# Kernel tuning notes

Hardware: AMD Instinct MI355X
Metric: run time of the kernel (lower is better)

The kernel has to match this reference:

```python
"""Hybrid diffusion / flow-matching backbone: 2 layers of one trunk over latent tokens with an un-noised context prefix.

Inputs:  x (BATCH, SEQ, D_MODEL) noisy latent tokens on a flattened grid (row = t // GRID_W, col = t % GRID_W)
         c (BATCH, D_MODEL) per-sample conditioning vector, ctx (BATCH, CTX_LEN, D_MODEL) context tokens,
         c_ctx (D_MODEL,) learned constant conditioning for context tokens, plus all weights.
Output:  (BATCH, SEQ, D_MODEL) latent stream after the final RMSNorm.
Even layers: bidirectional multi-scale retention (chunkwise) + multi-head latent attention as parallel head groups.
Odd layers:  multi-scale centred pooling mixer. Every layer ends with a gated ConvFFN. adaLN-style modulation.
"""
import jax, jax.numpy as jnp
from jax import lax
import numpy as np

D_MODEL = 2048
BATCH = 4
SEQ = 2048
DEPTH = 2

GRID_W = 64
CTX_LEN = 256
HEAD_DIM = 128
RET_HEADS = D_MODEL // (2 * HEAD_DIM)
RET_DK = HEAD_DIM
RET_DV = HEAD_DIM
RET_CHUNK = 128
MLA_HEADS = D_MODEL // (2 * HEAD_DIM)
MLA_DN = HEAD_DIM
MLA_DR = 64
MLA_DV = HEAD_DIM
MLA_Q_RANK = D_MODEL // 4
MLA_KV_RANK = D_MODEL // 8
MLA_SCALE = (MLA_DN + MLA_DR) ** -0.5
Q_BLOCK = 128
RET_W = RET_HEADS * RET_DK
RET_VW = RET_HEADS * RET_DV
IN_SPLITS = [RET_W, 2 * RET_W, 2 * RET_W + RET_VW, 2 * RET_W + 2 * RET_VW,
             2 * RET_W + 2 * RET_VW + MLA_Q_RANK, 2 * RET_W + 2 * RET_VW + MLA_Q_RANK + MLA_KV_RANK]
IN_COLS = 2 * RET_W + 2 * RET_VW + MLA_Q_RANK + MLA_KV_RANK + MLA_DR
MIX_W = RET_VW + MLA_HEADS * MLA_DV
POOL_WINDOWS = (2, 4, 8, 16)
POOL_G = D_MODEL // len(POOL_WINDOWS)
FFN_DIM = ((8 * D_MODEL // 3 + 255) // 256) * 256
ROPE_BASE = 10000.0
EPS = 1e-6


def rmsnorm(x, g):
    x32 = x.astype(jnp.float32)
    y = x32 * lax.rsqrt(jnp.mean(x32 * x32, axis=-1, keepdims=True) + EPS)
    return (y * g).astype(x.dtype)


def modulate(h, shift, scale):
    return h * (1.0 + scale) + shift


def ada_mod(cvec, w, b):
    m = jax.nn.silu(cvec) @ w + b
    return jnp.split(m, 6, axis=-1)


def axial_rope(rows, dim):
    row = jnp.broadcast_to(jnp.arange(rows, dtype=jnp.float32)[:, None], (rows, GRID_W)).reshape(-1)
    col = jnp.broadcast_to(jnp.arange(GRID_W, dtype=jnp.float32)[None, :], (rows, GRID_W)).reshape(-1)
    n_freq = dim // 4
    inv = ROPE_BASE ** (-jnp.arange(n_freq, dtype=jnp.float32) / n_freq)
    ang = jnp.concatenate([row[:, None] * inv, col[:, None] * inv], axis=-1)
    return jnp.cos(ang), jnp.sin(ang)


def apply_rope(x, cos, sin):
    if x.ndim == 4:
        cos, sin = cos[:, None, :], sin[:, None, :]
    half = x.shape[-1] // 2
    x1, x2 = x[..., :half], x[..., half:]
    return jnp.concatenate([x1 * cos - x2 * sin, x1 * sin + x2 * cos], axis=-1).astype(x.dtype)


def retention_scan(q, k, v, log_g, s0, strict):
    B, L, H, _ = q.shape
    n = L // RET_CHUNK

    def chunks(a):
        return a.reshape(B, n, RET_CHUNK, H, a.shape[-1]).transpose(1, 0, 3, 2, 4)

    idx = jnp.arange(RET_CHUNK, dtype=jnp.float32)
    diff = idx[:, None] - idx[None, :]
    mask = (diff > 0) if strict else (diff >= 0)
    decay_in = jnp.where(mask, jnp.exp(jnp.where(mask, diff, 0.0) * log_g[:, None, None]), 0.0)
    q_dec = jnp.exp((idx + 1.0) * log_g[:, None])[..., None]
    k_dec = jnp.exp((RET_CHUNK - 1.0 - idx) * log_g[:, None])[..., None]
    c_dec = jnp.exp(RET_CHUNK * log_g)[:, None, None]

    def step(s, qkv):
        qc, kc, vc = qkv
        inner = jnp.einsum('bhnd,bhmd->bhnm', qc, kc) * decay_in
        o = jnp.einsum('bhnm,bhme->bhne', inner, vc) + jnp.einsum('bhnd,bhde->bhne', qc * q_dec, s)
        s = s * c_dec + jnp.einsum('bhmd,bhme->bhde', kc * k_dec, vc)
        return s, o

    s, o = lax.scan(step, s0, (chunks(q), chunks(k), chunks(v)))
    return s, o.transpose(1, 0, 3, 2, 4).reshape(B, L, H, v.shape[-1])


def bidir_retention(rc, rl, log_f, log_b):
    qc, kc, vc = rc
    ql, kl, vl = rl
    fl = lambda a: jnp.flip(a, axis=1)
    s0 = jnp.zeros((qc.shape[0], RET_HEADS, RET_DK, RET_DV), jnp.float32)
    s_cf, o_cf = retention_scan(qc, kc, vc, log_f, s0, False)
    s_cb, o_cb = retention_scan(fl(qc), fl(kc), fl(vc), log_b, s0, True)
    _, o_lf = retention_scan(ql, kl, vl, log_f, s_cf, False)
    _, o_lb = retention_scan(fl(ql), fl(kl), fl(vl), log_b, s_cb, True)
    return o_cf + fl(o_cb), o_lf + fl(o_lb)


def mla_attention(qn, qr, kn, kr, v):
    B, Lq, H, _ = qn.shape
    nb = Lq // Q_BLOCK

    def to_blocks(a):
        return a.reshape(B, nb, Q_BLOCK, H, a.shape[-1]).swapaxes(0, 1)

    def one_block(qb):
        qn_b, qr_b = qb
        s = jnp.einsum('bqhd,bkhd->bhqk', qn_b, kn) + jnp.einsum('bqhd,bkd->bhqk', qr_b, kr)
        p = jax.nn.softmax(s.astype(jnp.float32) * MLA_SCALE, axis=-1).astype(v.dtype)
        return jnp.einsum('bhqk,bkhd->bqhd', p, v)

    o = lax.map(one_block, (to_blocks(qn), to_blocks(qr)))
    return o.swapaxes(0, 1).reshape(B, Lq, H, v.shape[-1])


def retention_mla_mixer(h_ctx, h_lat, rope_ret, rope_mla, w_in, q_norm_g, w_uq, kv_norm_g, w_ukv,
                        decay_f, decay_b, w_out, with_ctx):
    def project(h, rope_r, rope_m):
        B, L, _ = h.shape
        z = h @ w_in
        rq, rk, rv, rg, cq, ckv, kr = jnp.split(z, IN_SPLITS, axis=-1)
        rq = rq.reshape(B, L, RET_HEADS, RET_DK)
        rk = rk.reshape(B, L, RET_HEADS, RET_DK)
        rv = rv.reshape(B, L, RET_HEADS, RET_DV)
        q = (rmsnorm(cq, q_norm_g) @ w_uq).reshape(B, L, MLA_HEADS, MLA_DN + MLA_DR)
        kv = (rmsnorm(ckv, kv_norm_g) @ w_ukv).reshape(B, L, MLA_HEADS, MLA_DN + MLA_DV)
        qn, qr = q[..., :MLA_DN], q[..., MLA_DN:]
        kn, v = kv[..., :MLA_DN], kv[..., MLA_DN:]
        if rope_r is not None:
            rq, rk = apply_rope(rq, *rope_r), apply_rope(rk, *rope_r)
            qr, kr = apply_rope(qr, *rope_m), apply_rope(kr, *rope_m)
        ret = (rq.astype(jnp.float32), (rk * RET_DK ** -0.5).astype(jnp.float32), rv.astype(jnp.float32))
        return ret, rg, (qn, qr, kn, kr, v)

    ret_c, g_c, mla_c = project(h_ctx, None, None)
    ret_l, g_l, mla_l = project(h_lat, rope_ret, rope_mla)
    log_f = jax.nn.log_sigmoid(decay_f.astype(jnp.float32))
    log_b = jax.nn.log_sigmoid(decay_b.astype(jnp.float32))
    o_ret_c, o_ret_l = bidir_retention(ret_c, ret_l, log_f, log_b)

    def finish(o_ret, gate, o_mla, dtype):
        B, L = o_ret.shape[:2]
        o_ret = o_ret * lax.rsqrt(jnp.mean(o_ret * o_ret, axis=-1, keepdims=True) + EPS)
        o_ret = o_ret.astype(dtype).reshape(B, L, RET_VW) * jax.nn.silu(gate)
        return jnp.concatenate([o_ret, o_mla.reshape(B, L, MLA_HEADS * MLA_DV)], axis=-1) @ w_out

    qn_c, qr_c, kn_c, kr_c, v_c = mla_c
    qn_l, qr_l, kn_l, kr_l, v_l = mla_l
    o_mla_l = mla_attention(qn_l, qr_l, jnp.concatenate([kn_c, kn_l], axis=1),
                            jnp.concatenate([kr_c, kr_l], axis=1), jnp.concatenate([v_c, v_l], axis=1))
    y_lat = finish(o_ret_l, g_l, o_mla_l, h_lat.dtype)
    y_ctx = None
    if with_ctx:
        o_mla_c = mla_attention(qn_c, qr_c, kn_c, kr_c, v_c)
        y_ctx = finish(o_ret_c, g_c, o_mla_c, h_ctx.dtype)
    return y_ctx, y_lat


def multiscale_pool(h, w_pool, scale):
    B, L, D = h.shape
    hf = h.astype(jnp.float32)
    cs = jnp.concatenate([jnp.zeros((B, 1, D), jnp.float32), jnp.cumsum(hf, axis=1)], axis=1)
    t = jnp.arange(L)
    groups = []
    for gi, w in enumerate(POOL_WINDOWS):
        sl = slice(gi * POOL_G, (gi + 1) * POOL_G)
        lo = jnp.clip(t - w // 2, 0, L)
        hi = jnp.clip(t - w // 2 + w, 0, L)
        cnt = (hi - lo).astype(jnp.float32)[:, None]
        groups.append((cs[:, hi, sl] - cs[:, lo, sl]) / cnt - hf[:, :, sl])
    p = jnp.stack(groups, axis=2).astype(h.dtype)
    y = jnp.einsum('blgc,gcd->blgd', p, w_pool).reshape(B, L, D)
    return y * scale


def conv_ffn(h, w_up, conv_w, conv_b, w_down):
    u = h @ w_up
    up = jnp.pad(u, ((0, 0), (1, 1), (0, 0)))
    u = up[:, :-2] * conv_w[0] + up[:, 1:-1] * conv_w[1] + up[:, 2:] * conv_w[2] + conv_b
    a, g = jnp.split(u, 2, axis=-1)
    return (jax.nn.silu(g) * a) @ w_down


def setup_inputs(seed: int = 0) -> dict:
    key = jax.random.key(seed)
    ks = jax.random.split(key, 24)
    n_even = (DEPTH + 1) // 2
    n_odd = DEPTH // 2
    nrm = lambda k, s, sc: jax.random.normal(k, s, jnp.float32) * sc
    base_logit = jnp.asarray(np.log(2.0 ** (5 + np.arange(RET_HEADS)) - 1.0).astype(np.float32))
    return {
        "x": nrm(ks[0], (BATCH, SEQ, D_MODEL), 1.0),
        "c": nrm(ks[1], (BATCH, D_MODEL), 1.0),
        "ctx": nrm(ks[2], (BATCH, CTX_LEN, D_MODEL), 1.0),
        "c_ctx": nrm(ks[3], (D_MODEL,), 1.0),
        "ada_w": nrm(ks[4], (DEPTH, D_MODEL, 6 * D_MODEL), 0.02),
        "ada_b": nrm(ks[5], (DEPTH, 6 * D_MODEL), 0.01),
        "norm1_g": 1.0 + nrm(ks[6], (DEPTH, D_MODEL), 0.02),
        "norm2_g": 1.0 + nrm(ks[7], (DEPTH, D_MODEL), 0.02),
        "ffn_w_up": nrm(ks[8], (DEPTH, D_MODEL, 2 * FFN_DIM), D_MODEL ** -0.5),
        "ffn_conv_w": nrm(ks[9], (DEPTH, 3, 2 * FFN_DIM), 3 ** -0.5),
        "ffn_conv_b": nrm(ks[10], (DEPTH, 2 * FFN_DIM), 0.01),
        "ffn_w_down": nrm(ks[11], (DEPTH, FFN_DIM, D_MODEL), FFN_DIM ** -0.5),
        "mix_w_in": nrm(ks[12], (n_even, D_MODEL, IN_COLS), D_MODEL ** -0.5),
        "mla_q_norm_g": 1.0 + nrm(ks[13], (n_even, MLA_Q_RANK), 0.02),
        "mla_w_uq": nrm(ks[14], (n_even, MLA_Q_RANK, MLA_HEADS * (MLA_DN + MLA_DR)), MLA_Q_RANK ** -0.5),
        "mla_kv_norm_g": 1.0 + nrm(ks[15], (n_even, MLA_KV_RANK), 0.02),
        "mla_w_ukv": nrm(ks[16], (n_even, MLA_KV_RANK, MLA_HEADS * (MLA_DN + MLA_DV)), MLA_KV_RANK ** -0.5),
        "ret_decay_f": base_logit + nrm(ks[17], (n_even, RET_HEADS), 0.1),
        "ret_decay_b": base_logit + nrm(ks[18], (n_even, RET_HEADS), 0.1),
        "mix_w_out": nrm(ks[19], (n_even, MIX_W, D_MODEL), MIX_W ** -0.5),
        "pool_w": nrm(ks[20], (n_odd, len(POOL_WINDOWS), POOL_G, POOL_G), POOL_G ** -0.5),
        "pool_scale": 1.0 + nrm(ks[21], (n_odd, D_MODEL), 0.1),
        "final_g": 1.0 + nrm(ks[22], (D_MODEL,), 0.02),
    }


def reference(x, c, ctx, c_ctx, ada_w, ada_b, norm1_g, norm2_g, ffn_w_up, ffn_conv_w, ffn_conv_b, ffn_w_down,
              mix_w_in, mla_q_norm_g, mla_w_uq, mla_kv_norm_g, mla_w_ukv, ret_decay_f, ret_decay_b, mix_w_out,
              pool_w, pool_scale, final_g):
    rows = x.shape[1] // GRID_W
    rope_ret = axial_rope(rows, RET_DK)
    rope_mla = axial_rope(rows, MLA_DR)
    x_lat, x_ctx = x, ctx
    for l in range(DEPTH):
        j = l // 2
        with_ctx = l < DEPTH - 1
        sh1, sc1, g1, sh2, sc2, g2 = [m[:, None, :] for m in ada_mod(c, ada_w[l], ada_b[l])]
        h_lat = modulate(rmsnorm(x_lat, norm1_g[l]), sh1, sc1)
        if l % 2 == 0 or with_ctx:
            csh1, csc1, cg1, csh2, csc2, cg2 = ada_mod(c_ctx, ada_w[l], ada_b[l])
            h_ctx = modulate(rmsnorm(x_ctx, norm1_g[l]), csh1, csc1)
        if l % 2 == 0:
            o_ctx, o_lat = retention_mla_mixer(h_ctx, h_lat, rope_ret, rope_mla, mix_w_in[j], mla_q_norm_g[j],
                                               mla_w_uq[j], mla_kv_norm_g[j], mla_w_ukv[j], ret_decay_f[j],
                                               ret_decay_b[j], mix_w_out[j], with_ctx)
        else:
            o_lat = multiscale_pool(h_lat, pool_w[j], pool_scale[j])
            o_ctx = multiscale_pool(h_ctx, pool_w[j], pool_scale[j]) if with_ctx else None
        x_lat = x_lat + g1 * o_lat
        x_lat = x_lat + g2 * conv_ffn(modulate(rmsnorm(x_lat, norm2_g[l]), sh2, sc2),
                                      ffn_w_up[l], ffn_conv_w[l], ffn_conv_b[l], ffn_w_down[l])
        if with_ctx:
            x_ctx = x_ctx + cg1 * o_ctx
            x_ctx = x_ctx + cg2 * conv_ffn(modulate(rmsnorm(x_ctx, norm2_g[l]), csh2, csc2),
                                          ffn_w_up[l], ffn_conv_w[l], ffn_conv_b[l], ffn_w_down[l])
    return rmsnorm(x_lat, final_g)
```

## Files before the change

### kernel.hip

```cpp
#include <hip/hip_runtime.h>
#include <cstdio>
#include <cstdint>

#define GAS __attribute__((address_space(1)))
#define LAS __attribute__((address_space(3)))
typedef unsigned short bf16_t;
typedef short bf16x8 __attribute__((ext_vector_type(8)));
typedef short s16x4 __attribute__((ext_vector_type(4)));
typedef float f32x2 __attribute__((ext_vector_type(2)));
typedef float f32x4 __attribute__((ext_vector_type(4)));
typedef float f32x16 __attribute__((ext_vector_type(16)));
typedef unsigned u32x2 __attribute__((ext_vector_type(2)));
typedef unsigned u32x4 __attribute__((ext_vector_type(4)));

constexpr int DM = 2048, NB = 4, SEQ = 2048, CTX = 256, NH = 8, HD = 128;
constexpr int MLAT = NB * SEQ;
constexpr int MCTX = NB * CTX;
constexpr int MALL = MLAT + MCTX;
constexpr int NKEY = CTX + SEQ;
constexpr int FF = 5632, FF2 = 11264;
constexpr int INC = 4928, INP = 5120;
constexpr int QRANK = 512, KVRANK = 256, DR = 64;
constexpr int NADA = 6 * DM;
constexpr float EPS = 1e-6f;
constexpr int NCHUNK = 18;

constexpr size_t MiB = 1u << 20;
constexpr size_t WS_CTL = 0;
constexpr size_t WS_ADA = 1 * MiB;
constexpr size_t WS_RT128 = 2 * MiB;
constexpr size_t WS_RT64 = 3 * MiB;
constexpr size_t WS_RSTDQ = 3 * MiB + 512 * 1024;
constexpr size_t WS_RSTDKV = WS_RSTDQ + 64 * 1024;
constexpr size_t WS_RSTDX = WS_RSTDKV + 64 * 1024;
constexpr size_t WS_WIN = 4 * MiB;
constexpr size_t WS_WUQ = 24 * MiB;
constexpr size_t WS_WUKV = 26 * MiB;
constexpr size_t WS_WPOOL = 27 * MiB;
constexpr size_t WS_WOUT = 29 * MiB;
constexpr size_t WS_WUP = 37 * MiB;
constexpr size_t WS_WDN = 125 * MiB;
constexpr size_t WS_H = 169 * MiB;
constexpr size_t WS_RQ = 205 * MiB;
constexpr size_t WS_RK = 221 * MiB;
constexpr size_t WS_RV = 239 * MiB;
constexpr size_t WS_RG = 257 * MiB;
constexpr size_t WS_CQ = 273 * MiB;
constexpr size_t WS_CKV = 281 * MiB;
constexpr size_t WS_QN = 286 * MiB;
constexpr size_t WS_QR = 302 * MiB;
constexpr size_t WS_KN = 310 * MiB;
constexpr size_t WS_KR = 328 * MiB;
constexpr size_t WS_VC = 330 * MiB;
constexpr size_t WS_KVB = 348 * MiB;
constexpr size_t WS_ST = 420 * MiB;
constexpr size_t WS_MIX = 452 * MiB;
constexpr size_t WS_ACT = 484 * MiB;
constexpr size_t WS_Z = 572 * MiB;
constexpr size_t WS_Z3 = WS_Z + 48 * MiB;
constexpr size_t WS_SLOTS = 578 * MiB;
constexpr size_t WS_XB = 592 * MiB;
constexpr size_t WS_END = 752 * MiB;

constexpr int LDS_BYTES = 147456;

__device__ __forceinline__ unsigned f2bf(float f) { unsigned u = __builtin_bit_cast(unsigned, f); return (u + 0x7fffu + ((u >> 16) & 1u)) >> 16; }
__device__ __forceinline__ unsigned pk2(float lo, float hi) { return f2bf(lo) | (f2bf(hi) << 16); }
__device__ __forceinline__ float bf2f(unsigned short h) { return __builtin_bit_cast(float, (unsigned)h << 16); }
__device__ __forceinline__ float bflo(unsigned w) { return __builtin_bit_cast(float, w << 16); }
__device__ __forceinline__ float bfhi(unsigned w) { return __builtin_bit_cast(float, w & 0xffff0000u); }
__device__ __forceinline__ unsigned cvtpk(float lo, float hi) { unsigned r; asm volatile("v_cvt_pk_bf16_f32 %0, %1, %2" : "=v"(r) : "v"(lo), "v"(hi)); return r; }
__device__ __forceinline__ f32x4 ldbf4(const bf16_t* p) { const u32x2 w = *(const u32x2*)p; return (f32x4){bflo(w.x), bfhi(w.x), bflo(w.y), bfhi(w.y)}; }
__device__ __forceinline__ void stbf4(bf16_t* p, f32x4 v) { u32x2 w; w.x = cvtpk(v.x, v.y); w.y = cvtpk(v.z, v.w); *(u32x2*)p = w; }
__device__ __forceinline__ float wave_sum(float v) {
#pragma unroll
    for (int o = 1; o < 64; o <<= 1) v += __shfl_xor(v, o);
    return v;
}
__device__ __forceinline__ float silu_f(float v) { return v * __builtin_amdgcn_rcpf(1.f + __builtin_amdgcn_exp2f(v * -1.4426950408889634f)); }
__device__ __forceinline__ void sincos_acc(float x, float& s, float& c) {
    const double xd = (double)x; const double kq = __builtin_rint(xd * 0.63661977236758134308);
    const double r = (xd - kq * 1.57079632679489655800) - kq * 6.12323399573676603587e-17; const int q = ((int)kq) & 3;
    const double r2 = r * r;
    const double sp = r * (1.0 + r2 * (-1.0 / 6 + r2 * (1.0 / 120 + r2 * (-1.0 / 5040 + r2 * (1.0 / 362880 + r2 * (-1.0 / 39916800 + r2 * (1.0 / 6227020800.0)))))));
    const double cp = 1.0 + r2 * (-0.5 + r2 * (1.0 / 24 + r2 * (-1.0 / 720 + r2 * (1.0 / 40320 + r2 * (-1.0 / 3628800 + r2 * (1.0 / 479001600.0 + r2 * (-1.0 / 87178291200.0)))))));
    double sd, cd;
    if (q == 0) { sd = sp; cd = cp; } else if (q == 1) { sd = cp; cd = -sp; } else if (q == 2) { sd = -sp; cd = -cp; } else { sd = -cp; cd = sp; }
    s = (float)sd; c = (float)cd;
}

namespace pg8 {
constexpr int BM = 256, BK = 64, HALF = 128, HTB = HALF * BK * 2, STAGE_BYTES = 8 * HTB, NXCD = 8, WGM = 8;
__host__ __device__ __forceinline__ int lds_byte(int r, int c) { const int st = (r >> 4) * 2 + (c >> 5), rr = r & 15, cc = c & 31, ob = rr * 64 + cc * 2; return st * 1024 + (ob ^ (((ob >> 9) & 1) << 5)); }
__host__ __device__ __forceinline__ void stage_rc(int b, int& R, int& C) { const int st = b / 1024, sb = b % 1024, swz = sb ^ (((sb >> 9) & 1) << 5); R = (st >> 1) * 16 + swz / 64; C = (st & 1) * 32 + (swz % 64) / 2; }
__host__ __device__ __forceinline__ int perm32(int rho) { const int n = rho >> 4, i = rho & 15; return 8 * (i >> 2) + 4 * n + (i & 3); }

struct Unit { int pm, pn, g; };
struct Gemm { const bf16_t* A; const bf16_t* Bt; int K, lda, ldb; size_t a_g, b_g; };

struct TileOrder {
    int nM, nN, nwg, G, c;
    __device__ void init(int nM_, int nN_, int nG_, int G_, int c_) { nM = nM_; nN = nN_; nwg = nM_ * nN_ * nG_; G = G_; c = c_; }
    __device__ bool next(int i, Unit& u) const {
        const long L = (long)i * G + c; if (L >= nwg) return false;
        int wgid = (int)L; { const int q = nwg / NXCD, r = nwg % NXCD, xcd = wgid % NXCD, off = wgid / NXCD; wgid = (xcd < r ? xcd * (q + 1) : r * (q + 1) + (xcd - r) * q) + off; }
        const int per_g = nM * nN; u.g = wgid / per_g; const int w = wgid % per_g;
        const int nig = WGM * nN, gid = w / nig, fm = gid * WGM, gsz = (nM - fm) < WGM ? (nM - fm) : WGM;
        u.pm = fm + ((w % nig) % gsz); u.pn = (w % nig) / gsz; return true;
    }
};

struct EpiF32 {
    static constexpr bool PERM = false, AFTER_DRAIN = false, APERM = false;
    float* C; int ldc;
    __device__ __forceinline__ void operator()(const f32x4 (&acc)[2][2][4][2], const Unit& u, int wr, int wc, int fr, int fq) const {
        const int row0 = u.pm * BM + wr * 64 + fr, col0 = u.pn * BM + wc * 32 + 4 * fq;
#pragma unroll
        for (int ai = 0; ai < 2; ++ai)
#pragma unroll
            for (int m = 0; m < 4; ++m) { float* rowp = C + (size_t)(row0 + ai * HALF + m * 16) * ldc + col0;
#pragma unroll
                for (int bj = 0; bj < 2; ++bj)
#pragma unroll
                    for (int n = 0; n < 2; ++n) *(f32x4*)(rowp + bj * HALF + n * 16) = acc[ai][bj][m][n]; }
    }
};
struct EpiBf16 {
    static constexpr bool PERM = true, AFTER_DRAIN = false, APERM = false;
    bf16_t* O; int ldc;
    __device__ __forceinline__ void operator()(const f32x4 (&acc)[2][2][4][2], const Unit& u, int wr, int wc, int fr, int fq) const {
        const int row0 = u.pm * BM + wr * 64 + fr, col0 = u.pn * BM + wc * 32 + 8 * fq;
#pragma unroll
        for (int ai = 0; ai < 2; ++ai)
#pragma unroll
            for (int m = 0; m < 4; ++m) { bf16_t* rowp = O + (size_t)(row0 + ai * HALF + m * 16) * ldc + col0;
#pragma unroll
                for (int bj = 0; bj < 2; ++bj) { const f32x4 v0 = acc[ai][bj][m][0], v1 = acc[ai][bj][m][1];
                    u32x4 w; w.x = cvtpk(v0[0], v0[1]); w.y = cvtpk(v0[2], v0[3]); w.z = cvtpk(v1[0], v1[1]); w.w = cvtpk(v1[2], v1[3]);
                    *(u32x4*)(rowp + bj * HALF) = w; } }
    }
};
struct EpiResid {
    static constexpr bool PERM = true, AFTER_DRAIN = false, APERM = false;
    const bf16_t* base; bf16_t* out; const float* gate; const float* cscale; int gcols; float* ssq;
    __device__ __forceinline__ void operator()(const f32x4 (&acc)[2][2][4][2], const Unit& u, int wr, int wc, int fr, int fq) const {
        const int row0 = u.pm * BM + wr * 64 + fr, col0 = u.g * gcols + u.pn * BM + wc * 32 + 8 * fq;
        const float* gv = gate + (size_t)(u.pm >> 3) * NADA + col0;
        f32x4 gg[2][2];
#pragma unroll
        for (int bj = 0; bj < 2; ++bj)
#pragma unroll
            for (int n = 0; n < 2; ++n) { gg[bj][n] = *(const f32x4*)(gv + bj * HALF + n * 4); if (cscale) gg[bj][n] *= *(const f32x4*)(cscale + col0 + bj * HALF + n * 4); }
        u32x4 bsr[2][4][2];
#pragma unroll
        for (int ai = 0; ai < 2; ++ai)
#pragma unroll
            for (int m = 0; m < 4; ++m)
#pragma unroll
                for (int bj = 0; bj < 2; ++bj) bsr[ai][m][bj] = *(const u32x4*)(base + (size_t)(row0 + ai * HALF + m * 16) * DM + col0 + bj * HALF);
#pragma unroll
        for (int ai = 0; ai < 2; ++ai)
#pragma unroll
            for (int m = 0; m < 4; ++m) { const size_t off = (size_t)(row0 + ai * HALF + m * 16) * DM + col0; float sq = 0.f;
#pragma unroll
                for (int bj = 0; bj < 2; ++bj) { const u32x4 w = bsr[ai][m][bj];
                    const f32x4 o0 = (f32x4){bflo(w.x), bfhi(w.x), bflo(w.y), bfhi(w.y)} + gg[bj][0] * acc[ai][bj][m][0];
                    const f32x4 o1 = (f32x4){bflo(w.z), bfhi(w.z), bflo(w.w), bfhi(w.w)} + gg[bj][1] * acc[ai][bj][m][1];
                    sq += ((o0.x * o0.x + o0.y * o0.y) + (o0.z * o0.z + o0.w * o0.w)) + ((o1.x * o1.x + o1.y * o1.y) + (o1.z * o1.z + o1.w * o1.w));
                    u32x4 ov; ov.x = cvtpk(o0.x, o0.y); ov.y = cvtpk(o0.z, o0.w); ov.z = cvtpk(o1.x, o1.y); ov.w = cvtpk(o1.z, o1.w);
                    *(u32x4*)(out + off + bj * HALF) = ov; }
                if (ssq) { sq += __shfl_xor(sq, 16); sq += __shfl_xor(sq, 32); if (fq == 0) atomicAdd(ssq + row0 + ai * HALF + m * 16, sq); } }
    }
};

struct EpiSplit1 {
    static constexpr bool PERM = true, AFTER_DRAIN = false, APERM = false;
    unsigned char* ws;
    __device__ __forceinline__ void operator()(const f32x4 (&acc)[2][2][4][2], const Unit& u, int wr, int wc, int fr, int fq) const {
        const int pn = u.pn, pm = u.pm; const bool lat = pm < 32;
        const int b = lat ? (pm >> 3) : (pm - 32); const int t0 = lat ? ((pm & 7) * 256) : 0;
        const int rloc0 = wr * 64 + fr, j8 = wc * 32 + fq * 8;
        if (pn < 8) {
            const bool isk = pn >= 4; if (!isk && !lat) return;
            const float ksc = isk ? 0.08838834764831845f : 1.0f;
            f32x4 cs[2][4][2];
#pragma unroll
            for (int ai = 0; ai < 2; ++ai)
#pragma unroll
                for (int m = 0; m < 4; ++m) { const int tt = t0 + rloc0 + ai * HALF + m * 16;
                    cs[ai][m][0] = (f32x4){1.f, 0.f, 1.f, 0.f}; cs[ai][m][1] = (f32x4){1.f, 0.f, 1.f, 0.f};
                    if (lat) { const f32x4* rt = (const f32x4*)(ws + WS_RT128) + ((tt * 64 + (j8 >> 1)) >> 1); cs[ai][m][0] = rt[0]; cs[ai][m][1] = rt[1]; } }
#pragma unroll
            for (int ai = 0; ai < 2; ++ai)
#pragma unroll
                for (int m = 0; m < 4; ++m) { const int tt = t0 + rloc0 + ai * HALF + m * 16;
                    const f32x4 c0 = cs[ai][m][0], c1 = cs[ai][m][1];
#pragma unroll
                    for (int bj = 0; bj < 2; ++bj) { const int h = 2 * (pn & 3) + bj; const f32x4 v0 = acc[ai][bj][m][0], v1 = acc[ai][bj][m][1];
                        u32x4 w;
                        w.x = cvtpk((v0.x * c0.x - v0.y * c0.y) * ksc, (v0.x * c0.y + v0.y * c0.x) * ksc); w.y = cvtpk((v0.z * c0.z - v0.w * c0.w) * ksc, (v0.z * c0.w + v0.w * c0.z) * ksc);
                        w.z = cvtpk((v1.x * c1.x - v1.y * c1.y) * ksc, (v1.x * c1.y + v1.y * c1.x) * ksc); w.w = cvtpk((v1.z * c1.z - v1.w * c1.w) * ksc, (v1.z * c1.w + v1.w * c1.z) * ksc);
                        bf16_t* dst = isk ? (bf16_t*)(ws + WS_RK) + ((size_t)(b * NH + h) * NKEY + (lat ? CTX + tt : tt)) * HD + j8 : (bf16_t*)(ws + WS_RQ) + ((size_t)(b * NH + h) * SEQ + tt) * HD + j8;
                        *(u32x4*)dst = w; } }
        } else if (pn < 12) {
#pragma unroll
            for (int ai = 0; ai < 2; ++ai)
#pragma unroll
                for (int m = 0; m < 4; ++m) { const int tt = t0 + rloc0 + ai * HALF + m * 16;
#pragma unroll
                    for (int bj = 0; bj < 2; ++bj) { const int h = 2 * (pn - 8) + bj; const f32x4 v0 = acc[ai][bj][m][0], v1 = acc[ai][bj][m][1];
                        u32x4 w; w.x = cvtpk(v0.x, v0.y); w.y = cvtpk(v0.z, v0.w); w.z = cvtpk(v1.x, v1.y); w.w = cvtpk(v1.z, v1.w);
                        *(u32x4*)((bf16_t*)(ws + WS_RV) + ((size_t)(b * NH + h) * NKEY + (lat ? CTX + tt : tt)) * HD + j8) = w; } }
        } else if (pn < 18) {
            if (!lat) return;
            const bool isg = pn < 16; float* ssq = (float*)(ws + WS_RSTDQ);
#pragma unroll
            for (int ai = 0; ai < 2; ++ai)
#pragma unroll
                for (int m = 0; m < 4; ++m) { const int row = pm * 256 + rloc0 + ai * HALF + m * 16; float s = 0.f;
#pragma unroll
                    for (int bj = 0; bj < 2; ++bj) { const f32x4 v0 = acc[ai][bj][m][0], v1 = acc[ai][bj][m][1];
                        u32x4 w; w.x = cvtpk(v0.x, v0.y); w.y = cvtpk(v0.z, v0.w); w.z = cvtpk(v1.x, v1.y); w.w = cvtpk(v1.z, v1.w);
                        s += (v0.x * v0.x + v0.y * v0.y) + (v0.z * v0.z + v0.w * v0.w) + (v1.x * v1.x + v1.y * v1.y) + (v1.z * v1.z + v1.w * v1.w);
                        bf16_t* dst = isg ? (bf16_t*)(ws + WS_RG) + (size_t)row * 1024 + (pn - 12) * 256 + bj * HALF + j8 : (bf16_t*)(ws + WS_CQ) + (size_t)row * QRANK + (pn - 16) * 256 + bj * HALF + j8;
                        *(u32x4*)dst = w; }
                    if (!isg) { s += __shfl_xor(s, 16); s += __shfl_xor(s, 32); if (fq == 0) atomicAdd(ssq + row, s); } }
        } else if (pn == 18) {
            float* ssq = (float*)(ws + WS_RSTDKV);
#pragma unroll
            for (int ai = 0; ai < 2; ++ai)
#pragma unroll
                for (int m = 0; m < 4; ++m) { const int row = pm * 256 + rloc0 + ai * HALF + m * 16; float s = 0.f;
#pragma unroll
                    for (int bj = 0; bj < 2; ++bj) { const f32x4 v0 = acc[ai][bj][m][0], v1 = acc[ai][bj][m][1];
                        u32x4 w; w.x = cvtpk(v0.x, v0.y); w.y = cvtpk(v0.z, v0.w); w.z = cvtpk(v1.x, v1.y); w.w = cvtpk(v1.z, v1.w);
                        s += (v0.x * v0.x + v0.y * v0.y) + (v0.z * v0.z + v0.w * v0.w) + (v1.x * v1.x + v1.y * v1.y) + (v1.z * v1.z + v1.w * v1.w);
                        *(u32x4*)((bf16_t*)(ws + WS_CKV) + (size_t)row * KVRANK + bj * HALF + j8) = w; }
                    s += __shfl_xor(s, 16); s += __shfl_xor(s, 32); if (fq == 0) atomicAdd(ssq + row, s); }
        } else {
            if (wc >= 2) return;
#pragma unroll
            for (int ai = 0; ai < 2; ++ai)
#pragma unroll
                for (int m = 0; m < 4; ++m) { const int tt = t0 + rloc0 + ai * HALF + m * 16;
                    f32x4 c0 = {1.f, 0.f, 1.f, 0.f}, c1 = {1.f, 0.f, 1.f, 0.f};
                    if (lat) { const f32x4* rt = (const f32x4*)(ws + WS_RT64) + ((tt * 32 + (j8 >> 1)) >> 1); c0 = rt[0]; c1 = rt[1]; }
                    const f32x4 v0 = acc[ai][0][m][0], v1 = acc[ai][0][m][1];
                    u32x4 w;
                    w.x = cvtpk(v0.x * c0.x - v0.y * c0.y, v0.x * c0.y + v0.y * c0.x); w.y = cvtpk(v0.z * c0.z - v0.w * c0.w, v0.z * c0.w + v0.w * c0.z);
                    w.z = cvtpk(v1.x * c1.x - v1.y * c1.y, v1.x * c1.y + v1.y * c1.x); w.w = cvtpk(v1.z * c1.z - v1.w * c1.w, v1.z * c1.w + v1.w * c1.z);
                    *(u32x4*)((bf16_t*)(ws + WS_KR) + ((size_t)b * NKEY + (lat ? CTX + tt : tt)) * DR + j8) = w; }
        }
    }
};
struct EpiLowRank {
    static constexpr bool PERM = true, AFTER_DRAIN = false, APERM = false;
    unsigned char* ws; int mode;
    __device__ __forceinline__ void operator()(const f32x4 (&acc)[2][2][4][2], const Unit& u, int wr, int wc, int fr, int fq) const {
        const int pn = u.pn, pm = u.pm; const bool lat = pm < 32;
        const int b = lat ? (pm >> 3) : (pm - 32); const int t0 = lat ? ((pm & 7) * 256) : 0;
        const int rloc0 = wr * 64 + fr, j8 = wc * 32 + fq * 8;
        const float* ssq = (const float*)(ws + (mode == 0 ? WS_RSTDQ : WS_RSTDKV)); const float invn = mode == 0 ? 1.0f / QRANK : 1.0f / KVRANK;
#pragma unroll
        for (int ai = 0; ai < 2; ++ai)
#pragma unroll
            for (int m = 0; m < 4; ++m) { const int rl = rloc0 + ai * HALF + m * 16, tt = t0 + rl; const float rs = 1.0f / sqrtf(ssq[pm * 256 + rl] * invn + EPS);
                if (mode == 0 && pn >= 4) {
#pragma unroll
                    for (int bj = 0; bj < 2; ++bj) { const int o = 256 * (pn - 4) + HALF * bj + j8, h = o >> 6, jj = o & 63;
                        const f32x4* rt = (const f32x4*)(ws + WS_RT64) + ((tt * 32 + (jj >> 1)) >> 1); const f32x4 c0 = rt[0], c1 = rt[1];
                        const f32x4 v0 = acc[ai][bj][m][0] * rs, v1 = acc[ai][bj][m][1] * rs;
                        u32x4 w;
                        w.x = cvtpk(v0.x * c0.x - v0.y * c0.y, v0.x * c0.y + v0.y * c0.x); w.y = cvtpk(v0.z * c0.z - v0.w * c0.w, v0.z * c0.w + v0.w * c0.z);
                        w.z = cvtpk(v1.x * c1.x - v1.y * c1.y, v1.x * c1.y + v1.y * c1.x); w.w = cvtpk(v1.z * c1.z - v1.w * c1.w, v1.z * c1.w + v1.w * c1.z);
                        *(u32x4*)((bf16_t*)(ws + WS_QR) + ((size_t)(b * NH + h) * SEQ + tt) * DR + jj) = w; }
                } else {
#pragma unroll
                    for (int bj = 0; bj < 2; ++bj) { const int h = 2 * (pn & 3) + bj; const f32x4 v0 = acc[ai][bj][m][0] * rs, v1 = acc[ai][bj][m][1] * rs;
                        u32x4 w; w.x = cvtpk(v0.x, v0.y); w.y = cvtpk(v0.z, v0.w); w.z = cvtpk(v1.x, v1.y); w.w = cvtpk(v1.z, v1.w);
                        bf16_t* dst = mode == 0 ? (bf16_t*)(ws + WS_QN) + ((size_t)(b * NH + h) * SEQ + tt) * HD + j8
                                                : (bf16_t*)(ws + (pn < 4 ? WS_KN : WS_VC)) + ((size_t)(b * NH + h) * NKEY + (lat ? CTX + tt : tt)) * HD + j8;
                        *(u32x4*)dst = w; } }
            }
    }
};

__device__ __forceinline__ float dpp_shr1(float x) { return __builtin_bit_cast(float, __builtin_amdgcn_update_dpp(0, __builtin_bit_cast(int, x), 0x111, 0xf, 0xf, true)); }
__device__ __forceinline__ float dpp_shl1(float x) { return __builtin_bit_cast(float, __builtin_amdgcn_update_dpp(0, __builtin_bit_cast(int, x), 0x101, 0xf, 0xf, true)); }
__device__ __forceinline__ float dpp_ror1(float x) { return __builtin_bit_cast(float, __builtin_amdgcn_update_dpp(0, __builtin_bit_cast(int, x), 0x121, 0xf, 0xf, false)); }
__device__ __forceinline__ float dpp_ror15(float x) { return __builtin_bit_cast(float, __builtin_amdgcn_update_dpp(0, __builtin_bit_cast(int, x), 0x12f, 0xf, 0xf, false)); }
__device__ __forceinline__ float dpp_shr1_old(float o, float x) { const int oi = __builtin_bit_cast(int, o), xi = __builtin_bit_cast(int, x); return __builtin_bit_cast(float, __builtin_amdgcn_update_dpp(oi, xi, 0x111, 0xf, 0xf, false)); }
__device__ __forceinline__ float dpp_shl1_old(float o, float x) { const int oi = __builtin_bit_cast(int, o), xi = __builtin_bit_cast(int, x); return __builtin_bit_cast(float, __builtin_amdgcn_update_dpp(oi, xi, 0x101, 0xf, 0xf, false)); }
struct EpiConv {
    static constexpr bool PERM = true, AFTER_DRAIN = false, APERM = true;
    const float* cw; const float* cb; bf16_t* act; float* halo; LAS float* ex;
    __device__ __forceinline__ void operator()(const f32x4 (&acc)[2][2][4][2], const Unit& u, int wr, int wc, int fr, int fq) const {
        const int wid = wr * 4 + wc;
        LAS float* mine = ex + wid * 256;
        if (fr == 0) {
#pragma unroll
            for (int ai = 0; ai < 2; ++ai)
#pragma unroll
                for (int bj = 0; bj < 2; ++bj)
#pragma unroll
                    for (int n = 0; n < 2; ++n) *(LAS f32x4*)(mine + (ai * 2 + 0) * 64 + (bj * 2 + n) * 16 + fq * 4) = acc[ai][bj][0][n]; }
        if (fr == 15) {
#pragma unroll
            for (int ai = 0; ai < 2; ++ai)
#pragma unroll
                for (int bj = 0; bj < 2; ++bj)
#pragma unroll
                    for (int n = 0; n < 2; ++n) *(LAS f32x4*)(mine + (ai * 2 + 1) * 64 + (bj * 2 + n) * 16 + fq * 4) = acc[ai][bj][3][n]; }
        if (wr == 0 && fr == 0) { float* hp = halo + (size_t)(u.pm * 4) * FF2 + u.pn * 256 + wc * 32 + fq * 8;
#pragma unroll
            for (int bj = 0; bj < 2; ++bj)
#pragma unroll
                for (int n = 0; n < 2; ++n) { *(f32x4*)(hp + bj * HALF + n * 4) = acc[0][bj][0][n]; *(f32x4*)(hp + FF2 + bj * HALF + n * 4) = acc[0][bj][1][n]; } }
        if (wr == 1 && fr == 15) { float* hp = halo + (size_t)(u.pm * 4 + 2) * FF2 + u.pn * 256 + wc * 32 + fq * 8;
#pragma unroll
            for (int bj = 0; bj < 2; ++bj)
#pragma unroll
                for (int n = 0; n < 2; ++n) { *(f32x4*)(hp + bj * HALF + n * 4) = acc[1][bj][2][n]; *(f32x4*)(hp + FF2 + bj * HALF + n * 4) = acc[1][bj][3][n]; } }
        const int f0 = u.pn * 128 + wc * 32 + fq * 8;
        f32x4 W0[2][2], W1[2][2], W2[2][2], BB[2][2];
#pragma unroll
        for (int n = 0; n < 2; ++n)
#pragma unroll
            for (int bj = 0; bj < 2; ++bj) { const float* p = cw + bj * FF + f0 + 4 * n; W0[n][bj] = *(const f32x4*)p; W1[n][bj] = *(const f32x4*)(p + FF2); W2[n][bj] = *(const f32x4*)(p + 2 * FF2); BB[n][bj] = *(const f32x4*)(cb + bj * FF + f0 + 4 * n); }
        asm volatile("s_waitcnt lgkmcnt(0)" ::: "memory"); __builtin_amdgcn_s_barrier(); asm volatile("" ::: "memory");
        const LAS float* theirs = ex + (wid ^ 4) * 256;
        const int row0 = u.pm * BM + wr * 64 + 4 * fr;
#pragma unroll
        for (int ai = 0; ai < 2; ++ai) {
            f32x4 vpe[2][2], vne[2][2];
#pragma unroll
            for (int n = 0; n < 2; ++n)
#pragma unroll
                for (int bj = 0; bj < 2; ++bj) {
                    const bool hasp = (wr == 1) || (ai == 1); const int slotp = (wr == 1) ? (ai * 2 + 1) : 1;
                    const bool hasn = (wr == 0) || (ai == 0); const int slotn = (wr == 0) ? (ai * 2) : 2;
                    const f32x4 bp = hasp ? *(const LAS f32x4*)(theirs + slotp * 64 + (bj * 2 + n) * 16 + fq * 4) : (f32x4){0.f, 0.f, 0.f, 0.f};
                    const f32x4 bn = hasn ? *(const LAS f32x4*)(theirs + slotn * 64 + (bj * 2 + n) * 16 + fq * 4) : (f32x4){0.f, 0.f, 0.f, 0.f};
#pragma unroll
                    for (int j = 0; j < 4; ++j) { const float lastv = acc[ai][bj][3][n][j], firstv = acc[ai][bj][0][n][j];
                        vpe[n][bj][j] = dpp_shr1_old(bp[j], lastv); vne[n][bj][j] = dpp_shl1_old(bn[j], firstv); } }
#pragma unroll
            for (int m = 0; m < 4; ++m) {
                u32x4 w;
#pragma unroll
                for (int n = 0; n < 2; ++n) {
                    f32x4 up[2];
#pragma unroll
                    for (int bj = 0; bj < 2; ++bj) { const f32x4 v = acc[ai][bj][m][n];
                        const f32x4 vp = (m > 0) ? acc[ai][bj][m > 0 ? m - 1 : 0][n] : vpe[n][bj];
                        const f32x4 vn = (m < 3) ? acc[ai][bj][m < 3 ? m + 1 : 3][n] : vne[n][bj];
                        up[bj] = BB[n][bj] + W1[n][bj] * v + W0[n][bj] * vp + W2[n][bj] * vn; }
                    const f32x4 a = up[0], gt = up[1];
                    const unsigned lo = cvtpk(a.x * silu_f(gt.x), a.y * silu_f(gt.y)), hi = cvtpk(a.z * silu_f(gt.z), a.w * silu_f(gt.w));
                    if (n == 0) { w.x = lo; w.y = hi; } else { w.z = lo; w.w = hi; } }
                *(u32x4*)(act + (size_t)(row0 + ai * HALF + m) * FF + f0) = w; }
        }
    }
};

struct EpiResidNorm {
    static constexpr bool PERM = true, AFTER_DRAIN = true, APERM = false;
    const float* base; const bf16_t* baseb; bf16_t* xout; const float* gate; const float* cscale; int gcols;
    const float* nw; const float* msh; const float* msc; bf16_t* hout; float* fout;
    float* slots; unsigned* cnt;
    __device__ __forceinline__ void fused(f32x4 (&acc)[2][2][4][2], const Unit& u, int wr, int wc, int fr, int fq, LAS unsigned char* lds, int wid, int lane) const {
        LAS float* P = (LAS float*)lds; LAS float* S = (LAS float*)(lds + 4096); LAS unsigned* flag = (LAS unsigned*)(lds + 4096 + 1024);
        const int rl0 = wr * 64 + fr, row0 = u.pm * BM + rl0, col0 = u.g * gcols + u.pn * BM + wc * 32 + 8 * fq;
        const int b = u.pm >> 3, tile = (u.g * gcols) / 256 + u.pn, tid = wid * 64 + lane;
        {   const float* gv = gate + (size_t)b * NADA + col0;
            f32x4 gg[2][2];
#pragma unroll
            for (int bj = 0; bj < 2; ++bj)
#pragma unroll
                for (int n = 0; n < 2; ++n) { gg[bj][n] = *(const f32x4*)(gv + bj * HALF + n * 4); if (cscale) gg[bj][n] *= *(const f32x4*)(cscale + col0 + bj * HALF + n * 4); }
#pragma unroll
            for (int ai = 0; ai < 2; ++ai) {
                if (baseb) {
                    u32x4 bsr[4][2];
#pragma unroll
                    for (int m = 0; m < 4; ++m)
#pragma unroll
                        for (int bj = 0; bj < 2; ++bj) bsr[m][bj] = *(const u32x4*)(baseb + (size_t)(row0 + ai * HALF + m * 16) * DM + col0 + bj * HALF);
#pragma unroll
                    for (int m = 0; m < 4; ++m) { const size_t off = (size_t)(row0 + ai * HALF + m * 16) * DM + col0; float sq = 0.f;
#pragma unroll
                        for (int bj = 0; bj < 2; ++bj) { const u32x4 w = bsr[m][bj];
                            const f32x4 o0 = (f32x4){bflo(w.x), bfhi(w.x), bflo(w.y), bfhi(w.y)} + gg[bj][0] * acc[ai][bj][m][0];
                            const f32x4 o1 = (f32x4){bflo(w.z), bfhi(w.z), bflo(w.w), bfhi(w.w)} + gg[bj][1] * acc[ai][bj][m][1];
                            sq += ((o0.x * o0.x + o0.y * o0.y) + (o0.z * o0.z + o0.w * o0.w)) + ((o1.x * o1.x + o1.y * o1.y) + (o1.z * o1.z + o1.w * o1.w));
                            acc[ai][bj][m][0] = o0; acc[ai][bj][m][1] = o1;
                            if (xout) { u32x4 ov; ov.x = cvtpk(o0.x, o0.y); ov.y = cvtpk(o0.z, o0.w); ov.z = cvtpk(o1.x, o1.y); ov.w = cvtpk(o1.z, o1.w); *(u32x4*)(xout + off + bj * HALF) = ov; } }
                        sq += __shfl_xor(sq, 16); sq += __shfl_xor(sq, 32);
                        if (fq == 0) P[(rl0 + ai * HALF + m * 16) * 4 + wc] = sq; }
                } else {
                    f32x4 bsf[4][2][2];
#pragma unroll
                    for (int m = 0; m < 4; ++m)
#pragma unroll
                        for (int bj = 0; bj < 2; ++bj)
#pragma unroll
                            for (int n = 0; n < 2; ++n) bsf[m][bj][n] = *(const f32x4*)(base + (size_t)(row0 + ai * HALF + m * 16) * DM + col0 + bj * HALF + n * 4);
#pragma unroll
                    for (int m = 0; m < 4; ++m) { const size_t off = (size_t)(row0 + ai * HALF + m * 16) * DM + col0; float sq = 0.f;
#pragma unroll
                        for (int bj = 0; bj < 2; ++bj)
#pragma unroll
                            for (int n = 0; n < 2; ++n) { const f32x4 o = bsf[m][bj][n] + gg[bj][n] * acc[ai][bj][m][n];
                                sq += (o.x * o.x + o.y * o.y) + (o.z * o.z + o.w * o.w); acc[ai][bj][m][n] = o;
                                if (xout) stbf4(xout + off + bj * HALF + n * 4, o); }
                        sq += __shfl_xor(sq, 16); sq += __shfl_xor(sq, 32);
                        if (fq == 0) P[(rl0 + ai * HALF + m * 16) * 4 + wc] = sq; }
                }
                asm volatile("" ::: "memory");
            }
        }
        asm volatile("s_waitcnt lgkmcnt(0)" ::: "memory"); __builtin_amdgcn_s_barrier(); asm volatile("" ::: "memory");
        if (tid < 256) { const float tot = (P[tid * 4 + 0] + P[tid * 4 + 1]) + (P[tid * 4 + 2] + P[tid * 4 + 3]);
            __hip_atomic_store(slots + (size_t)(u.pm * BM + tid) * 8 + tile, tot, __ATOMIC_RELAXED, __HIP_MEMORY_SCOPE_AGENT); }
        asm volatile("s_waitcnt vmcnt(0)" ::: "memory");
        if (wid < 4 && lane == 0) __hip_atomic_fetch_add(cnt + 64 * u.pm, 1u, __ATOMIC_RELAXED, __HIP_MEMORY_SCOPE_AGENT);
        if (wid == 0) {
            unsigned spins = 0;
            while ((unsigned)__builtin_amdgcn_readfirstlane(__hip_atomic_load(cnt + 64 * u.pm, __ATOMIC_RELAXED, __HIP_MEMORY_SCOPE_AGENT)) < 32u) { __builtin_amdgcn_s_sleep(2); if (++spins > (1u << 20)) break; }
            __builtin_amdgcn_fence(__ATOMIC_ACQUIRE, "agent");
            if (lane == 0) flag[0] = 1u;
        }
        asm volatile("s_waitcnt vmcnt(0) lgkmcnt(0)" ::: "memory"); __builtin_amdgcn_s_barrier(); asm volatile("" ::: "memory");
        if (tid < 256) { const float* sl = slots + (size_t)(u.pm * BM + tid) * 8; float tot = 0.f;
#pragma unroll
            for (int t = 0; t < 8; ++t) tot += __hip_atomic_load(sl + t, __ATOMIC_RELAXED, __HIP_MEMORY_SCOPE_AGENT);
            S[tid] = 1.0f / sqrtf(tot * (1.0f / DM) + EPS); }
        asm volatile("s_waitcnt lgkmcnt(0)" ::: "memory"); __builtin_amdgcn_s_barrier(); asm volatile("" ::: "memory");
        f32x4 ma[2][2], mb[2][2];
#pragma unroll
        for (int bj = 0; bj < 2; ++bj)
#pragma unroll
            for (int n = 0; n < 2; ++n) { const int c = col0 + bj * HALF + n * 4; ma[bj][n] = *(const f32x4*)(nw + c); mb[bj][n] = (f32x4){0.f, 0.f, 0.f, 0.f};
                if (msc) { ma[bj][n] *= (*(const f32x4*)(msc + (size_t)b * NADA + c) + 1.0f); mb[bj][n] = *(const f32x4*)(msh + (size_t)b * NADA + c); } }
#pragma unroll
        for (int ai = 0; ai < 2; ++ai)
#pragma unroll
            for (int m = 0; m < 4; ++m) { const float rs = S[rl0 + ai * HALF + m * 16]; const size_t off = (size_t)(row0 + ai * HALF + m * 16) * DM + col0;
#pragma unroll
                for (int bj = 0; bj < 2; ++bj) { const f32x4 y0 = (acc[ai][bj][m][0] * rs) * ma[bj][0] + mb[bj][0], y1 = (acc[ai][bj][m][1] * rs) * ma[bj][1] + mb[bj][1];
                    if (hout) { u32x4 w; w.x = cvtpk(y0.x, y0.y); w.y = cvtpk(y0.z, y0.w); w.z = cvtpk(y1.x, y1.y); w.w = cvtpk(y1.z, y1.w); *(u32x4*)(hout + off + bj * HALF) = w; }
                    else { *(f32x4*)(fout + off + bj * HALF) = y0; *(f32x4*)(fout + off + bj * HALF + 4) = y1; } } }
    }
};

template <class Epi, bool ALIGN_EPI>
__device__ __forceinline__ void gemm_phase(LAS unsigned char* lds, const Gemm g, const TileOrder& S, const Epi& E, const int tid) {
    const int wid = __builtin_amdgcn_readfirstlane(tid >> 6), lane = tid & 63, wr = wid >> 2, wc = wid & 3, fr = lane & 15, fq = lane >> 4;
    const int K = g.K, nt = K / BK;
    unsigned voffA[2], voffB[2];
#pragma unroll
    for (int i = 0; i < 2; ++i) { int R, C; stage_rc(wid * 2048 + i * 1024 + lane * 16, R, C); const int Rb = Epi::PERM ? ((R & ~31) + perm32(R & 31)) : R;
        const int Ra = Epi::APERM ? ((R & ~63) + 4 * (R & 15) + ((R >> 4) & 3)) : R;
        voffA[i] = (unsigned)(Ra * g.lda + C) * 2u; voffB[i] = (unsigned)(Rb * g.ldb + C) * 2u; }
    const size_t kstep = (size_t)(BK * 2);
    const size_t hstepA = (size_t)HALF * g.lda * 2, hstepB = (size_t)HALF * g.ldb * 2;
    const unsigned ldsw = (unsigned)wid * 2048u, ldsbase = (unsigned)__builtin_amdgcn_readfirstlane((int)(unsigned)(uintptr_t)lds);
    const int aoff = lds_byte(wr * 64 + fr, fq * 8), boff = lds_byte(wc * 32 + fr, fq * 8);
#define PG8_SA(b, h) (((b) * 2 + (h)) * HTB)
#define PG8_SB(b, h) ((4 + (b) * 2 + (h)) * HTB)
#define PG8_STAGE(bufoff, gbase, voff) do { const char* gb_ = (const char*)(gbase); const char* gb1_ = gb_ - 1024; const unsigned m0v_ = ldsbase + (unsigned)(bufoff) + ldsw; \
          \
        asm volatile("s_mov_b32 m0, %0\n\ts_nop 0\n\tglobal_load_lds_dwordx4 %1, %3\n\tglobal_load_lds_dwordx4 %2, %4 offset:1024" \
                     :: "s"(m0v_), "v"((voff)[0]), "v"((voff)[1]), "s"(gb_), "s"(gb1_) : "memory", "m0"); } while (0)
#define PG8_LDA(dst, b, h) do { _Pragma("unroll") for (int m = 0; m < 4; ++m) _Pragma("unroll") for (int k = 0; k < 2; ++k) dst[m][k] = *(const LAS bf16x8*)(lds + PG8_SA(b, h) + aoff + m * 2048 + k * 1024); } while (0)
#define PG8_LDB(dst, b, h) do { _Pragma("unroll") for (int n = 0; n < 2; ++n) _Pragma("unroll") for (int k = 0; k < 2; ++k) dst[n][k] = *(const LAS bf16x8*)(lds + PG8_SB(b, h) + boff + n * 2048 + k * 1024); } while (0)
#define PG8_MMA(ai, bj, At, Bt) do { __builtin_amdgcn_s_setprio(1); _Pragma("unroll") for (int m = 0; m < 4; ++m) _Pragma("unroll") for (int n = 0; n < 2; ++n) _Pragma("unroll") for (int k = 0; k < 2; ++k) \
        acc[ai][bj][m][n] = __builtin_amdgcn_mfma_f32_16x16x32_bf16(Bt[n][k], At[m][k], acc[ai][bj][m][n], 0, 0, 0); __builtin_amdgcn_s_setprio(0); } while (0)
#define PG8_WAIT_V(n) asm volatile("s_waitcnt vmcnt(" #n ")" ::: "memory")
#define PG8_WAIT_VL8 asm volatile("s_waitcnt vmcnt(8) lgkmcnt(0)" ::: "memory")
#define PG8_WAIT_L(n) asm volatile("s_waitcnt lgkmcnt(" #n ")" ::: "memory")
#define PG8_BAR __builtin_amdgcn_s_barrier()
#define PG8_SCHED __builtin_amdgcn_sched_barrier(0)
    Unit cur, nxt; int ui = 0;
    if (!S.next(0, cur)) return;
    f32x4 acc[2][2][4][2];
#pragma unroll
    for (int a = 0; a < 2; ++a)
#pragma unroll
        for (int b = 0; b < 2; ++b)
#pragma unroll
            for (int m = 0; m < 4; ++m)
#pragma unroll
                for (int n = 0; n < 2; ++n) acc[a][b][m][n] = (f32x4){0.f, 0.f, 0.f, 0.f};
    bf16x8 At[4][2], B0[2][2], B1[2][2];
    const char* cA = (const char*)g.A + (size_t)cur.g * g.a_g + (size_t)cur.pm * 2 * hstepA; const char* cB = (const char*)g.Bt + (size_t)cur.g * g.b_g + (size_t)cur.pn * 2 * hstepB;
    PG8_STAGE(PG8_SB(0, 0), cB, voffB); PG8_STAGE(PG8_SB(0, 1), cB + hstepB, voffB); PG8_STAGE(PG8_SA(0, 0), cA, voffA); PG8_STAGE(PG8_SA(0, 1), cA + hstepA, voffA);
    if (wr == 1) PG8_BAR;
    PG8_WAIT_V(2); PG8_BAR;
    PG8_STAGE(PG8_SB(1, 0), cB + kstep, voffB); PG8_STAGE(PG8_SA(1, 0), cA + kstep, voffA); PG8_STAGE(PG8_SB(1, 1), cB + hstepB + kstep, voffB);
    PG8_WAIT_V(6); PG8_BAR;
    for (;;) {
        const bool has_next = S.next(ui + 1, nxt);
        const char* nA = has_next ? (const char*)g.A + (size_t)nxt.g * g.a_g + (size_t)nxt.pm * 2 * hstepA : cA;
        const char* nB = has_next ? (const char*)g.Bt + (size_t)nxt.g * g.b_g + (size_t)nxt.pn * 2 * hstepB : cB;
        for (int t = 0; t < nt; t += 2) {
            const bool last = (t == nt - 2);
            const char* a1 = cA + (size_t)(t + 1) * kstep;
            const char* a2 = last ? nA : cA + (size_t)(t + 2) * kstep; const char* b2 = last ? nB : cB + (size_t)(t + 2) * kstep;
            const char* a3 = a2 + kstep; const char* b3 = b2 + kstep;
            PG8_LDB(B0, 0, 0); PG8_LDB(B1, 0, 1); PG8_SCHED; PG8_LDA(At, 0, 0); PG8_STAGE(PG8_SA(1, 1), a1 + hstepA, voffA);
            PG8_WAIT_L(0); PG8_BAR; PG8_MMA(0, 0, At, B0); PG8_MMA(0, 1, At, B1); PG8_SCHED; PG8_WAIT_V(8); PG8_BAR; PG8_SCHED;
            PG8_STAGE(PG8_SA(0, 0), a2, voffA); PG8_SCHED; PG8_LDA(At, 0, 1); PG8_STAGE(PG8_SB(0, 0), b2, voffB); PG8_STAGE(PG8_SB(0, 1), b2 + hstepB, voffB);
            PG8_WAIT_L(0); PG8_BAR; PG8_MMA(1, 0, At, B0); PG8_MMA(1, 1, At, B1); PG8_SCHED; PG8_WAIT_V(8); PG8_BAR; PG8_SCHED;
            PG8_LDB(B0, 1, 0); PG8_LDB(B1, 1, 1); PG8_SCHED; PG8_LDA(At, 1, 0); PG8_STAGE(PG8_SA(0, 1), a2 + hstepA, voffA);
            PG8_WAIT_L(0); PG8_BAR; PG8_MMA(0, 0, At, B0); PG8_MMA(0, 1, At, B1); PG8_SCHED; PG8_WAIT_V(8); PG8_BAR; PG8_SCHED;
            PG8_STAGE(PG8_SA(1, 0), a3, voffA); PG8_SCHED; PG8_LDA(At, 1, 1); PG8_STAGE(PG8_SB(1, 0), b3, voffB); PG8_STAGE(PG8_SB(1, 1), b3 + hstepB, voffB);
            PG8_WAIT_L(0); PG8_BAR; PG8_MMA(1, 0, At, B0); PG8_MMA(1, 1, At, B1); PG8_SCHED; PG8_WAIT_V(8); PG8_BAR; PG8_SCHED;
        }
        if constexpr (ALIGN_EPI) { if (wr == 0) PG8_BAR; }
        if constexpr (!Epi::AFTER_DRAIN) E(acc, cur, wr, wc, fr, fq);
        if (!has_next) break;
#pragma unroll
        for (int a = 0; a < 2; ++a)
#pragma unroll
            for (int b = 0; b < 2; ++b)
#pragma unroll
                for (int m = 0; m < 4; ++m)
#pragma unroll
                    for (int n = 0; n < 2; ++n) acc[a][b][m][n] = (f32x4){0.f, 0.f, 0.f, 0.f};
        cur = nxt; cA = nA; cB = nB; ++ui;
        if constexpr (ALIGN_EPI) { if (wr == 1) PG8_BAR; }
    }
    PG8_WAIT_V(0);
    if constexpr (!ALIGN_EPI) { if (wr == 0) PG8_BAR; }
    PG8_BAR;
    if constexpr (Epi::AFTER_DRAIN) E.fused(acc, cur, wr, wc, fr, fq, lds, wid, lane);
#undef PG8_SA
#undef PG8_SB
#undef PG8_STAGE
#undef PG8_LDA
#undef PG8_LDB
#undef PG8_MMA
#undef PG8_WAIT_V
#undef PG8_WAIT_L
#undef PG8_WAIT_VL8
#undef PG8_BAR
#undef PG8_SCHED
}
__device__ __forceinline__ f32x4 pgp_y(const LAS char* Yb, const LAS float* rsd, const int j) {
    const u32x2 w = *(const LAS u32x2*)(Yb + j * 128); const float sc = rsd[j];
    return (f32x4){bflo(w.x) * sc, bfhi(w.x) * sc, bflo(w.y) * sc, bfhi(w.y) * sc};
}
}

namespace att {
constexpr int QBLK = 32, KVBLK = 64;
constexpr float SCALE = 0.072168783648703220f;
constexpr float THR = 8.f;
constexpr int SHM_V = 16384, SHM_KN = 16384, SHM_KR = 8192;
#define KSWZ(row, colB) ((row) * 256 + ((colB) ^ (((row) & 7) << 4)))
#define KRSWZ(row, colB) ((row) * 128 + ((colB) ^ (((row) & 7) << 4)))
#define SBAR() __builtin_amdgcn_sched_barrier(0)
#define LDS_BAR() asm volatile("s_waitcnt lgkmcnt(0)\n\ts_barrier" ::: "memory")
__device__ __forceinline__ int crow(int r, int hi) { return (r & 3) + 8 * (r >> 2) + 4 * hi; }
__device__ __forceinline__ void partialSM(f32x16& p0, f32x16& p1, float& m_reg, float& mn, float& alpha) {
  constexpr float C = SCALE * 1.4426950408889634f;
  float pmax = p0[0];
#pragma unroll
  for (int r = 1; r < 16; ++r) pmax = fmaxf(pmax, p0[r]);
#pragma unroll
  for (int r = 0; r < 16; ++r) pmax = fmaxf(pmax, p1[r]);
  { auto rr = __builtin_amdgcn_permlane32_swap(__float_as_uint(pmax), __float_as_uint(pmax), false, false);
    pmax = fmaxf(__uint_as_float(rr[0]), __uint_as_float(rr[1])); }
  if (__builtin_expect(__all(pmax - m_reg <= THR / SCALE), 1)) { mn = m_reg; alpha = 1.f; }
  else { mn = fmaxf(m_reg, pmax); alpha = __builtin_amdgcn_exp2f((m_reg - mn) * C); m_reg = mn; }
  float mnC = -mn * C;
#pragma unroll
  for (int r = 0; r < 16; ++r) p0[r] = fmaf(p0[r], C, mnC);
#pragma unroll
  for (int r = 0; r < 16; ++r) p1[r] = fmaf(p1[r], C, mnC);
#pragma unroll
  for (int r = 0; r < 16; ++r) p0[r] = __builtin_amdgcn_exp2f(p0[r]);
}
#define PK4(P, BASE, OUT) do { unsigned a0 = cvtpk(P[BASE + 0], P[BASE + 1]), a1 = cvtpk(P[BASE + 2], P[BASE + 3]);   \
    unsigned b0 = cvtpk(P[BASE + 4], P[BASE + 5]), b1 = cvtpk(P[BASE + 6], P[BASE + 7]);                              \
    auto r0 = __builtin_amdgcn_permlane32_swap(a0, b0, false, false); auto r1 = __builtin_amdgcn_permlane32_swap(a1, b1, false, false); \
    u32x4 w = {r0[0], r1[0], r0[1], r1[1]}; OUT = *reinterpret_cast<bf16x8*>(&w); } while (0)
__device__ __forceinline__ void finishSM(f32x16& p0, f32x16& p1, float alpha, float& l_reg, bf16x8& pa0, bf16x8& pa1, bf16x8& pa2, bf16x8& pa3) {
#pragma unroll
  for (int r = 0; r < 16; ++r) p1[r] = __builtin_amdgcn_exp2f(p1[r]);
  float ps = 0;
#pragma unroll
  for (int r = 0; r < 16; ++r) ps += p0[r];
#pragma unroll
  for (int r = 0; r < 16; ++r) ps += p1[r];
  { auto rr = __builtin_amdgcn_permlane32_swap(__float_as_uint(ps), __float_as_uint(ps), false, false);
    ps = __uint_as_float(rr[0]) + __uint_as_float(rr[1]); }
  l_reg = l_reg * alpha + ps;
  PK4(p0, 0, pa0); PK4(p0, 8, pa1); PK4(p1, 0, pa2); PK4(p1, 8, pa3);
}
__device__ __forceinline__ void qkt128(f32x16& p0, f32x16& p1, const char* Ks, const bf16x8* qr, int r32, int hi) {
#pragma unroll
  for (int d0 = 0; d0 < 8; ++d0) { int cb = (d0 * 16 + hi * 8) * 2;
    bf16x8 b0 = *reinterpret_cast<const bf16x8*>(Ks + KSWZ(r32, cb));
    bf16x8 b1 = *reinterpret_cast<const bf16x8*>(Ks + KSWZ(32 + r32, cb));
    p0 = __builtin_amdgcn_mfma_f32_32x32x16_bf16(b0, qr[d0], p0, 0, 0, 0);
    p1 = __builtin_amdgcn_mfma_f32_32x32x16_bf16(b1, qr[d0], p1, 0, 0, 0); }
}
__device__ __forceinline__ void qkt64(f32x16& p0, f32x16& p1, const char* Ks, const bf16x8* qr, int r32, int hi) {
#pragma unroll
  for (int d0 = 0; d0 < 4; ++d0) { int cb = (d0 * 16 + hi * 8) * 2;
    bf16x8 b0 = *reinterpret_cast<const bf16x8*>(Ks + KRSWZ(r32, cb));
    bf16x8 b1 = *reinterpret_cast<const bf16x8*>(Ks + KRSWZ(32 + r32, cb));
    p0 = __builtin_amdgcn_mfma_f32_32x32x16_bf16(b0, qr[d0], p0, 0, 0, 0);
    p1 = __builtin_amdgcn_mfma_f32_32x32x16_bf16(b1, qr[d0], p1, 0, 0, 0); }
}
__device__ __forceinline__ int v_st(int k, int c) { const int kk = (k & ~0xC) | ((k & 4) << 1) | ((k & 8) >> 1); return ((kk >> 3) * 4 + (c >> 5)) * 512 + ((kk & 7) * 32 + (c & 31)) * 2; }
__device__ __forceinline__ int v_rd_base(int lane) { return ((lane & 3) << 3) | (((lane >> 2) & 3) << 6) | (((lane >> 4) & 1) << 5) | (((lane >> 5) & 1) << 8); }
constexpr int v_rd_off(int d0, int ks, int half) { return d0 * 512 + ks * 4096 + half * 2048; }
template <int OFF> __device__ __forceinline__ s16x4 tr_read(int vb) {
  s16x4 r; asm volatile("ds_read_b64_tr_b16 %0, %1 offset:%2" : "=&v"(r) : "v"(vb), "i"(OFF) : "memory"); return r;
}
#define PKLH(L, H) (bf16x8){L[0], L[1], L[2], L[3], H[0], H[1], H[2], H[3]}
template <int D0> __device__ __forceinline__ void pv_one(f32x16& od, int vb, bf16x8 pa0, bf16x8 pa1, bf16x8 pa2, bf16x8 pa3) {
  const s16x4 l0 = tr_read<v_rd_off(D0, 0, 0)>(vb), h0 = tr_read<v_rd_off(D0, 0, 1)>(vb), l1 = tr_read<v_rd_off(D0, 1, 0)>(vb), h1 = tr_read<v_rd_off(D0, 1, 1)>(vb);
  const s16x4 l2 = tr_read<v_rd_off(D0, 2, 0)>(vb), h2 = tr_read<v_rd_off(D0, 2, 1)>(vb), l3 = tr_read<v_rd_off(D0, 3, 0)>(vb), h3 = tr_read<v_rd_off(D0, 3, 1)>(vb);
  asm volatile("s_waitcnt lgkmcnt(0)" ::: "memory"); SBAR();
  od = __builtin_amdgcn_mfma_f32_32x32x16_bf16(pa0, PKLH(l0, h0), od, 0, 0, 0);
  od = __builtin_amdgcn_mfma_f32_32x32x16_bf16(pa1, PKLH(l1, h1), od, 0, 0, 0);
  od = __builtin_amdgcn_mfma_f32_32x32x16_bf16(pa2, PKLH(l2, h2), od, 0, 0, 0);
  od = __builtin_amdgcn_mfma_f32_32x32x16_bf16(pa3, PKLH(l3, h3), od, 0, 0, 0);
}
__device__ __forceinline__ void pv_d0(f32x16* o, int vb, bf16x8 pa0, bf16x8 pa1, bf16x8 pa2, bf16x8 pa3) {
  pv_one<0>(o[0], vb, pa0, pa1, pa2, pa3); pv_one<1>(o[1], vb, pa0, pa1, pa2, pa3); pv_one<2>(o[2], vb, pa0, pa1, pa2, pa3); pv_one<3>(o[3], vb, pa0, pa1, pa2, pa3);
}

__device__ __forceinline__ void mla_body(const bf16_t* __restrict__ Qn, const bf16_t* __restrict__ Qr, const bf16_t* __restrict__ Kn, const bf16_t* __restrict__ Kr,
                                         const bf16_t* __restrict__ Vh, bf16_t* __restrict__ Ob, int ldo, int seq, char* lds, const int tid) {
  const int wid = tid >> 6, lane = tid & 63, r32 = lane & 31, hi = lane >> 5;
  char* V_lds = lds; char* K_lds = lds + 2 * SHM_V; char* R_lds = lds + 2 * SHM_V + 2 * SHM_KN;
  float* ws = (float*)(lds + 2 * SHM_V + 2 * SHM_KN + 2 * SHM_KR) + wid * 64; float* li_l = ws; float* al_l = ws + 32;
  float m_reg = -1e30f, l_reg = 0; f32x16 o[4] = {}; bf16x8 qr[12];
  { const bf16_t* Qw = Qn + (long)(wid * QBLK + r32) * 128 + hi * 8;
#pragma unroll
    for (int d0 = 0; d0 < 8; ++d0) qr[d0] = *reinterpret_cast<const bf16x8*>(Qw + d0 * 16);
    const bf16_t* Qw2 = Qr + (long)(wid * QBLK + r32) * 64 + hi * 8;
#pragma unroll
    for (int d0 = 0; d0 < 4; ++d0) qr[8 + d0] = *reinterpret_cast<const bf16x8*>(Qw2 + d0 * 16); }
  const int sr = tid >> 4, sc = (tid & 15) * 8, vst0 = v_st(sr, sc), vst1 = v_st(32 + sr, sc);
  const int rr = tid >> 3, rc = (tid & 7) * 8;
  const int vb0 = (int)(uintptr_t)V_lds + v_rd_base(lane);
  bf16x8 svs0, svs1, sks0, sks1, skr;
#define SLOAD(k0) do { svs0 = *reinterpret_cast<const bf16x8*>(&Vh[(long)((k0) + sr) * 128 + sc]); svs1 = *reinterpret_cast<const bf16x8*>(&Vh[(long)((k0) + 32 + sr) * 128 + sc]); \
    sks0 = *reinterpret_cast<const bf16x8*>(&Kn[(long)((k0) + sr) * 128 + sc]); sks1 = *reinterpret_cast<const bf16x8*>(&Kn[(long)((k0) + 32 + sr) * 128 + sc]); \
    skr = *reinterpret_cast<const bf16x8*>(&Kr[(long)((k0) + rr) * 64 + rc]); } while (0)
#define SWRITE(b) do { *(bf16x8*)(V_lds + (b) * SHM_V + vst0) = svs0; *(bf16x8*)(V_lds + (b) * SHM_V + vst1) = svs1; int kc = sc * 2;               \
    *(bf16x8*)(K_lds + (b) * SHM_KN + KSWZ(sr, kc)) = sks0; *(bf16x8*)(K_lds + (b) * SHM_KN + KSWZ(32 + sr, kc)) = sks1;                       \
    *(bf16x8*)(R_lds + (b) * SHM_KR + KRSWZ(rr, rc * 2)) = skr; } while (0)
#define RESC(a) do { if (__any((a) < 1.f)) { if (hi == 0) al_l[r32] = (a); asm volatile("s_waitcnt lgkmcnt(0)" ::: "memory"); \
    _Pragma("unroll") for (int d = 0; d < 4; ++d) _Pragma("unroll") for (int r = 0; r < 16; ++r) o[d][r] *= al_l[crow(r, hi)]; } } while (0)
  const int NT = seq / KVBLK;
  SLOAD(0); asm volatile("s_waitcnt vmcnt(0)" ::: "memory"); SWRITE(0); __syncthreads();
  for (int j = 0; j < NT; ++j) {
    const int buf = j & 1;
    if (j + 1 < NT) SLOAD((j + 1) * KVBLK);
    f32x16 p0 = {}, p1 = {}; float mn, al; bf16x8 pa0, pa1, pa2, pa3;
    qkt128(p0, p1, K_lds + buf * SHM_KN, qr, r32, hi); qkt64(p0, p1, R_lds + buf * SHM_KR, qr + 8, r32, hi);
    partialSM(p0, p1, m_reg, mn, al);
    RESC(al);
    finishSM(p0, p1, al, l_reg, pa0, pa1, pa2, pa3); SBAR();
    pv_d0(o, vb0 + buf * SHM_V, pa0, pa1, pa2, pa3);
    if (j + 1 < NT) { asm volatile("s_waitcnt vmcnt(0)" ::: "memory"); SWRITE(buf ^ 1); }
    __syncthreads();
  }
  if (hi == 0) li_l[r32] = l_reg; asm volatile("s_waitcnt lgkmcnt(0)" ::: "memory");
  float rli[16];
#pragma unroll
  for (int r = 0; r < 16; ++r) rli[r] = __builtin_amdgcn_rcpf(li_l[crow(r, hi)]);
  char* OT = lds + wid * 8704;
  { char* OTw = OT + (4 * hi) * 272 + r32 * 2; asm volatile("" : "+v"(OTw));
#pragma unroll
    for (int r = 0; r < 16; ++r) { const int rc = (r & 3) + 8 * (r >> 2);
#pragma unroll
      for (int d0 = 0; d0 < 4; ++d0) *(unsigned short*)(OTw + rc * 272 + d0 * 64) = (unsigned short)f2bf(o[d0][r] * rli[r]); } }
  asm volatile("s_waitcnt lgkmcnt(0)" ::: "memory");
  bf16_t* Ow = Ob + (long)(wid * QBLK) * ldo;
  { int ln = r32 + 32 * hi; asm volatile("" : "+v"(ln));
    const int rw = ln >> 4, ch = ln & 15;
#pragma unroll
    for (int i = 0; i < 8; ++i) { const int row = i * 4 + rw;
      *(u32x4*)(Ow + (long)row * ldo + ch * 8) = *(const u32x4*)(OT + row * 272 + ch * 16); } }
#undef SLOAD
#undef SWRITE
#undef RESC
}
}


#define XB_TMO      128
#define XB_XCNT(j)  (256  + 64 * (j))
#define XB_XSUB(j)  (1280 + 64 * (j))
#define XB_XGEN(j)  (2304 + 64 * (j))
#define XB_TOP      3328
#define XB_TOPGEN   3392
#define XCD_BAR_WORDS 3456
#define XB_SPIN_CAP (1u << 18)
__device__ __forceinline__ unsigned xb_ld(unsigned* p)              { return __hip_atomic_load(p, __ATOMIC_RELAXED, __HIP_MEMORY_SCOPE_AGENT); }
__device__ __forceinline__ unsigned xb_add(unsigned* p, unsigned v) { return __hip_atomic_fetch_add(p, v, __ATOMIC_RELAXED, __HIP_MEMORY_SCOPE_AGENT); }
__device__ __forceinline__ unsigned xb_xcc_id() { return (unsigned)__builtin_amdgcn_s_getreg((3 << 11) | 20) & 0xFu; }
#define XB_SPIN(cond, bar) do { unsigned _sp = 0; while (cond) { __builtin_amdgcn_s_sleep(1); \
    if ((++_sp & 255u) == 0u) { if (xb_ld(&(bar)[XB_TMO])) break; if (_sp > XB_SPIN_CAP) { atomicAdd(&(bar)[XB_TMO], 1u); break; } } } } while (0)
struct XcdBarrier { unsigned* bar; unsigned x; volatile LAS unsigned* st; };
__device__ __forceinline__ XcdBarrier xcd_barrier_post(unsigned* bar, volatile LAS unsigned* st) {
    XcdBarrier b; b.bar = bar; b.x = xb_xcc_id(); b.st = st;
    if (threadIdx.x == 0) (void)xb_add(&bar[XB_XCNT(b.x)], 1u);
    return b;
}
__device__ __forceinline__ void xcd_barrier_complete(unsigned* bar, unsigned x, unsigned& nloc, unsigned& nx) {
    const unsigned G = gridDim.x * gridDim.y * gridDim.z;
    unsigned sum, cnt, mine, sp = 0u;
    for (;;) {
        sum = 0u; cnt = 0u; mine = 0u;
#pragma unroll
        for (unsigned j = 0; j < 16; ++j) { const unsigned c = xb_ld(&bar[XB_XCNT(j)]); sum += c; cnt += (c > 0u) ? 1u : 0u; mine = (j == x) ? c : mine; }
        if (sum == G) break;
        __builtin_amdgcn_s_sleep(1);
        if ((++sp & 255u) == 0u) { if (xb_ld(&bar[XB_TMO])) break; if (sp > XB_SPIN_CAP) { atomicAdd(&bar[XB_TMO], 1u); break; } }
    }
    nloc = mine > 0u ? mine : 1u; nx = cnt > 0u ? cnt : 1u;
}
__device__ __forceinline__ void xcd_barrier(const XcdBarrier& b) {
    asm volatile("s_waitcnt vmcnt(0)" ::: "memory");
    __syncthreads();
    if (threadIdx.x == 0) {
        unsigned* bar = b.bar;
        __builtin_amdgcn_s_waitcnt(0);
        unsigned nloc = b.st[0], nx = b.st[1];
        if (nloc == 0u) { xcd_barrier_complete(bar, b.x, nloc, nx); b.st[0] = nloc; b.st[1] = nx; }
        const unsigned old = xb_add(&bar[XB_XSUB(b.x)], 1u);
        const unsigned gen = old / nloc;
        if (old + 1u == (gen + 1u) * nloc) {
            __builtin_amdgcn_fence(__ATOMIC_RELEASE, "agent");
            asm volatile("s_waitcnt vmcnt(0)" ::: "memory");
            const unsigned og = xb_add(&bar[XB_TOP], 1u);
            const unsigned tg = og / nx;
            if (og + 1u == (tg + 1u) * nx) xb_add(&bar[XB_TOPGEN], 1u);
            else XB_SPIN(xb_ld(&bar[XB_TOPGEN]) == tg, bar);
            __builtin_amdgcn_fence(__ATOMIC_ACQUIRE, "agent");
            xb_add(&bar[XB_XGEN(b.x)], 1u);
            asm volatile("s_waitcnt vmcnt(0)" ::: "memory");
        } else {
            XB_SPIN(xb_ld(&bar[XB_XGEN(b.x)]) == gen, bar);
            __builtin_amdgcn_fence(__ATOMIC_ACQUIRE, "agent");
            asm volatile("s_waitcnt vmcnt(0)" ::: "memory");
        }
    }
    __syncthreads();
}
constexpr int MISC_OFF = LDS_BYTES - 256;
constexpr size_t CTL_ZERO_BYTES = 64 * 1024;

struct Args { const float* in[23]; float* out; unsigned char* ws; int ph_lo, ph_hi; };

#ifndef ONLYMASK
#define ONLYMASK 0xffffffffu
#endif
#define EN(p) (((ONLYMASK) >> (p)) & 1u)
#ifndef REPMASK
#define REPMASK 0u
#endif
#define REP(p) (((REPMASK) >> (p)) & 1u)
enum Phase { PH_PREP = 0, PH_NORM1, PH_G1, PH_SPLIT1, PH_G2, PH_G3, PH_SPLIT2, PH_R1, PH_R2, PH_ATTN, PH_R3, PH_G4, PH_NORM2A, PH_G5, PH_CONVA, PH_G6,
             PH_RSTD, PH_POOL, PH_G7, PH_NORM2B, PH_G8, PH_CONVB, PH_G9, PH_FINAL, PH_COUNT };

__device__ __forceinline__ int map_col(int id, int n) {
    if (id == 0) return n;
    if (id == 1) { if (n < 2048) { const int j = n & 127; return (n & ~127) + (j >> 1) + (j & 1) * 64; } if (n < 4864) return n; if (n < INC) { const int j = n - 4864; return 4864 + (j >> 1) + (j & 1) * 32; } return -1; }
    if (id == 2) { if (n < 1024) return (n >> 7) * 192 + (n & 127); const int j = n - 1024, h = j >> 6, jj = j & 63; return h * 192 + 128 + (jj >> 1) + (jj & 1) * 32; }
    if (id == 3) { if (n < 1024) return (n >> 7) * 256 + (n & 127); const int j = n - 1024; return (j >> 7) * 256 + 128 + (j & 127); }
    return ((n >> 7) & 1) * FF + (n >> 8) * 128 + (n & 127);
}
__device__ __forceinline__ bool map_contig(int id, int n0) { return id == 1 ? (n0 >= 2048 && n0 + 32 <= 4864) : (id == 2 ? n0 < 1024 : true); }
struct TItem { const float* W; bf16_t* WT; const float* ks; int K, N, k0, n0, src; bool fast; };
__device__ __forceinline__ void titem_load(const TItem& t, f32x4 (&v)[8], int lane) {
    if (t.fast) { const int kr = lane >> 3, c4 = (lane & 7) * 4;
#pragma unroll
        for (int i = 0; i < 8; ++i) v[i] = __builtin_nontemporal_load((const f32x4*)(t.W + (size_t)(t.k0 + 8 * i + kr) * t.N + t.src + c4)); }
}
__device__ __forceinline__ void titem_process(const TItem& t, const f32x4 (&v)[8], LAS float* scr, int lane) {
    if (t.fast) { const int kr = lane >> 3, c4 = (lane & 7) * 4;
#pragma unroll
        for (int i = 0; i < 8; ++i) { f32x4 x = v[i]; if (t.ks) x *= t.ks[t.k0 + 8 * i + kr]; LAS float* d = scr + (8 * i + kr) * 33 + c4; d[0] = x.x; d[1] = x.y; d[2] = x.z; d[3] = x.w; }
    } else {
#pragma unroll 8
        for (int i = 0; i < 32; ++i) { const int kk = 2 * i + (lane >> 5); float x = 0.f; if (t.src >= 0) { x = t.W[(size_t)(t.k0 + kk) * t.N + t.src]; if (t.ks) x *= t.ks[t.k0 + kk]; } scr[kk * 33 + (lane & 31)] = x; }
    }
    asm volatile("s_waitcnt lgkmcnt(0)" ::: "memory");
    const int c = lane & 7;
#pragma unroll
    for (int j = 0; j < 4; ++j) { const int n = (lane >> 3) + 8 * j; const LAS float* sp = scr + (8 * c) * 33 + n;
        u32x4 o; o.x = pk2(sp[0 * 33], sp[1 * 33]); o.y = pk2(sp[2 * 33], sp[3 * 33]); o.z = pk2(sp[4 * 33], sp[5 * 33]); o.w = pk2(sp[6 * 33], sp[7 * 33]);
        *(u32x4*)(t.WT + (size_t)(t.n0 + n) * t.K + t.k0 + 8 * c) = o; }
    asm volatile("s_waitcnt lgkmcnt(0)" ::: "memory");
}


#define x_in (args.in[0])
#define c_in (args.in[1])
#define ctx_in (args.in[2])
#define cctx_in (args.in[3])
#define ada_w (args.in[4])
#define ada_b (args.in[5])
#define norm1_g (args.in[6])
#define norm2_g (args.in[7])
#define w_up (args.in[8])
#define conv_w (args.in[9])
#define conv_b (args.in[10])
#define w_down (args.in[11])
#define w_in (args.in[12])
#define qn_g (args.in[13])
#define w_uq (args.in[14])
#define kvn_g (args.in[15])
#define w_ukv (args.in[16])
#define dec_f (args.in[17])
#define dec_b (args.in[18])
#define w_out (args.in[19])
#define pool_w (args.in[20])
#define pool_scale (args.in[21])
#define final_g (args.in[22])
#define X (args.out)
#define ADA ((float*)(ws + WS_ADA))
#define RT128 ((f32x2*)(ws + WS_RT128))
#define RT64 ((f32x2*)(ws + WS_RT64))
#define RSTDQ ((float*)(ws + WS_RSTDQ))
#define RSTDKV ((float*)(ws + WS_RSTDKV))
#define RSTDX ((float*)(ws + WS_RSTDX))
#define WIN ((bf16_t*)(ws + WS_WIN))
#define WUQ ((bf16_t*)(ws + WS_WUQ))
#define WUKV ((bf16_t*)(ws + WS_WUKV))
#define WPOOL ((bf16_t*)(ws + WS_WPOOL))
#define WOUT ((bf16_t*)(ws + WS_WOUT))
#define WUP ((bf16_t*)(ws + WS_WUP))
#define WDN ((bf16_t*)(ws + WS_WDN))
#define H ((bf16_t*)(ws + WS_H))
#define XB2 ((bf16_t*)(ws + WS_MIX))
#define RQ ((bf16_t*)(ws + WS_RQ))
#define RK ((bf16_t*)(ws + WS_RK))
#define RV ((bf16_t*)(ws + WS_RV))
#define RG ((bf16_t*)(ws + WS_RG))
#define CQ ((bf16_t*)(ws + WS_CQ))
#define CKV ((bf16_t*)(ws + WS_CKV))
#define QN ((bf16_t*)(ws + WS_QN))
#define QR ((bf16_t*)(ws + WS_QR))
#define KN ((bf16_t*)(ws + WS_KN))
#define KR ((bf16_t*)(ws + WS_KR))
#define VC ((bf16_t*)(ws + WS_VC))
#define KVB ((bf16_t*)(ws + WS_KVB))
#define ST ((bf16_t*)(ws + WS_ST))
#define MIX ((bf16_t*)(ws + WS_MIX))
#define ACT ((bf16_t*)(ws + WS_ACT))
#define Z1 ((float*)(ws + WS_Z))
#define Z2 ((float*)(ws + WS_Z))
#define Z3 ((float*)(ws + WS_Z3))
#define U ((bf16_t*)(ws + WS_Z))
#define HALO ((float*)(ws + WS_Z))
#define XB ((bf16_t*)(ws + WS_XB))
#define PH_PARAMS const Args& args, unsigned char* ws, LAS unsigned char* lds, unsigned char* lds_raw, const int tid, const int lane, const int wave, const int bid, const int G, const int gw, const int NGW, const int ph
#define PH_CALL(p) args, ws, lds, lds_raw, tid, lane, wave, bid, G, gw, NGW, (p)
constexpr int CV_I0 = 32 * 160, CV_I1 = 8 * 48, CV_I2 = 4 * 64, CV_I3 = 32 * 64, CV_I4 = 32 * 352, CV_I6 = 88 * 64, CV_I8 = 8 * 16;
constexpr int CV_N0 = CV_I0 + CV_I1 + CV_I2 + CV_I3 + CV_I4 + CV_I6, CV_N1 = CV_I4 + CV_I6 + 4 * CV_I8;
__device__ __forceinline__ void convert_weights(PH_PARAMS, const int set, const int lo, const int hi, const int vw, const int nvw) {
    LAS float* scr = (LAS float*)(lds + wave * 16896);
    auto decode = [&](int it) -> TItem {
        TItem t; int r = it, nblk, id;
        if (set == 0) {
            if (r < CV_I0) { t.W = w_in; t.K = DM; t.N = INC; t.WT = WIN; t.ks = nullptr; nblk = 160; id = 1; }
            else if ((r -= CV_I0) < CV_I1) { t.W = w_uq; t.K = QRANK; t.N = 1536; t.WT = WUQ; t.ks = qn_g; nblk = 48; id = 2; }
            else if ((r -= CV_I1) < CV_I2) { t.W = w_ukv; t.K = KVRANK; t.N = 2048; t.WT = WUKV; t.ks = kvn_g; nblk = 64; id = 3; }
            else if ((r -= CV_I2) < CV_I3) { t.W = w_out; t.K = DM; t.N = DM; t.WT = WOUT; t.ks = nullptr; nblk = 64; id = 0; }
            else if ((r -= CV_I3) < CV_I4) { t.W = w_up; t.K = DM; t.N = FF2; t.WT = WUP; t.ks = nullptr; nblk = 352; id = 4; }
            else { r -= CV_I4; t.W = w_down; t.K = FF; t.N = DM; t.WT = WDN; t.ks = nullptr; nblk = 64; id = 0; }
        } else {
            if (r < CV_I4) { t.W = w_up + (size_t)DM * FF2; t.K = DM; t.N = FF2; t.WT = WUP + (size_t)FF2 * DM; t.ks = nullptr; nblk = 352; id = 4; }
            else if ((r -= CV_I4) < CV_I6) { t.W = w_down + (size_t)FF * DM; t.K = FF; t.N = DM; t.WT = WDN + (size_t)DM * FF; t.ks = nullptr; nblk = 64; id = 0; }
            else { r -= CV_I6; const int gi = r / CV_I8; r %= CV_I8; t.W = pool_w + (size_t)gi * 512 * 512; t.K = 512; t.N = 512; t.WT = WPOOL + (size_t)gi * 512 * 512; t.ks = nullptr; nblk = 16; id = 0; }
        }
        t.k0 = 64 * (r / nblk); t.n0 = 32 * (r % nblk); t.fast = map_contig(id, t.n0); t.src = map_col(id, t.fast ? t.n0 : t.n0 + (lane & 31));
        return t; };
    for (int it = lo + vw; it < hi; it += 2 * nvw) {
        const bool hb = it + nvw < hi;
        const TItem ta = decode(it), tb = decode(hb ? it + nvw : it);
        f32x4 va[8], vb[8];
        titem_load(ta, va, lane); if (hb) titem_load(tb, vb, lane);
        titem_process(ta, va, scr, lane); if (hb) titem_process(tb, vb, scr + 2112, lane);
    }
}

constexpr int CT_W_IN = 16 * 40, CT_W_UQ = 4 * 12, CT_W_UKV = 2 * 16, CT_W_OUT = 16 * 16, CT_W_UP = 16 * 88, CT_W_DN = 44 * 16, CT_POOL = 4 * 4;
constexpr int CT_N0 = CT_W_IN + CT_W_UQ + CT_W_UKV + CT_W_OUT + CT_W_UP + CT_W_DN, CT_N1 = CT_W_UP + CT_W_DN + 4 * CT_POOL;
struct CTile { const float* W; bf16_t* WT; const float* ks; int K, N, k0, n0, runA, runB, mode; };
__device__ __forceinline__ const float* ct_opaque(const float* p) { asm volatile("" : "+s"(p)); return p; }
__device__ __forceinline__ void ct_decode(const Args& args, unsigned char* ws, const int set, int r, CTile& t) {
    int ntn, nt, kt; t.ks = nullptr; t.mode = 0;
    if (set == 0 && r < CT_W_IN) { ntn = 40; kt = r / ntn; nt = r % ntn; t.W = ct_opaque(w_in); t.K = DM; t.N = INC; t.WT = WIN;
        if (nt < 16) { t.runA = nt * 128; t.runB = t.runA + 64; t.mode = 1; } else if (nt < 38) { t.runA = nt * 128; t.runB = t.runA + 64; } else if (nt == 38) { t.runA = 4864; t.runB = -1; t.mode = 2; } else { t.runA = -1; t.runB = -1; } }
    else if (set == 0 && (r -= CT_W_IN) < CT_W_UQ) { ntn = 12; kt = r / ntn; nt = r % ntn; t.W = ct_opaque(w_uq); t.K = QRANK; t.N = 1536; t.WT = WUQ; t.ks = qn_g;
        if (nt < 8) { t.runA = nt * 192; t.runB = t.runA + 64; } else { const int h0 = 2 * (nt - 8); t.runA = h0 * 192 + 128; t.runB = (h0 + 1) * 192 + 128; t.mode = 2; } }
    else if (set == 0 && (r -= CT_W_UQ) < CT_W_UKV) { ntn = 16; kt = r / ntn; nt = r % ntn; t.W = ct_opaque(w_ukv); t.K = KVRANK; t.N = 2048; t.WT = WUKV; t.ks = kvn_g;
        t.runA = nt < 8 ? nt * 256 : (nt - 8) * 256 + 128; t.runB = t.runA + 64; }
    else if (set == 0 && (r -= CT_W_UKV) < CT_W_OUT) { ntn = 16; kt = r / ntn; nt = r % ntn; t.W = ct_opaque(w_out); t.K = DM; t.N = DM; t.WT = WOUT; t.runA = nt * 128; t.runB = t.runA + 64; }
    else if (set == 0 ? (r -= CT_W_OUT) < CT_W_UP : r < CT_W_UP) { ntn = 88; kt = r / ntn; nt = r % ntn; const int l = set; t.W = ct_opaque(w_up + (size_t)l * DM * FF2); t.K = DM; t.N = FF2; t.WT = WUP + (size_t)l * FF2 * DM;
        t.runA = (nt & 1) * FF + (nt >> 1) * 128; t.runB = t.runA + 64; }
    else if ((r -= CT_W_UP) < CT_W_DN) { ntn = 16; kt = r / ntn; nt = r % ntn; const int l = set; t.W = ct_opaque(w_down + (size_t)l * FF * DM); t.K = FF; t.N = DM; t.WT = WDN + (size_t)l * DM * FF; t.runA = nt * 128; t.runB = t.runA + 64; }
    else { r -= CT_W_DN; const int gi = r / CT_POOL; r %= CT_POOL; ntn = 4; kt = r / ntn; nt = r % ntn; t.W = ct_opaque(pool_w + (size_t)gi * 512 * 512); t.K = 512; t.N = 512; t.WT = WPOOL + (size_t)gi * 512 * 512; t.runA = nt * 128; t.runB = t.runA + 64; }
    t.k0 = kt * 128; t.n0 = nt * 128;
}
__device__ __forceinline__ void ct_load(const CTile& t, f32x4 (&v)[8], const int wave, const int lane) {
    const int c = (lane & 31) * 4, run = c < 64 ? t.runA : t.runB;
    if (t.runA < 0 && t.runB < 0) {
#pragma unroll
        for (int i = 0; i < 8; ++i) v[i] = (f32x4){0.f, 0.f, 0.f, 0.f};
        return; }
    const int runc = run >= 0 ? run : t.runA;
    const float* p = t.W + (size_t)(t.k0 + wave * 16 + (lane >> 5)) * t.N + runc + (c & 63);
#pragma unroll
    for (int i = 0; i < 8; ++i) v[i] = __builtin_nontemporal_load((const f32x4*)(p + (size_t)(2 * i) * t.N));
    if (run < 0) {
#pragma unroll
        for (int i = 0; i < 8; ++i) v[i] = (f32x4){0.f, 0.f, 0.f, 0.f}; }
}
__device__ __forceinline__ void ct_put(const CTile& t, const f32x4 (&v)[8], LAS float* T, const int wave, const int lane) {
    const int c = (lane & 31) * 4, row0 = wave * 16 + (lane >> 5);
#pragma unroll
    for (int i = 0; i < 8; ++i) { f32x4 x = v[i]; const int row = row0 + 2 * i; if (t.ks) x *= t.ks[t.k0 + row]; LAS float* d = T + row * 129 + c; d[0] = x.x; d[1] = x.y; d[2] = x.z; d[3] = x.w; }
}
__device__ __forceinline__ void ct_store(const CTile& t, const LAS float* T, const int wave, const int lane) {
    const int c8 = lane & 7;
#pragma unroll
    for (int j = 0; j < 4; ++j) { const int half = j & 1, n = wave * 16 + (j >> 1) * 8 + (lane >> 3), kk0 = half * 64 + c8 * 8;
        const int lc = t.mode == 0 ? n : (t.mode == 1 ? (n >> 1) + (n & 1) * 64 : (n & 64) + ((n & 63) >> 1) + (n & 1) * 32);
        const LAS float* sp = T + kk0 * 129 + lc;
        u32x4 o; o.x = pk2(sp[0 * 129], sp[1 * 129]); o.y = pk2(sp[2 * 129], sp[3 * 129]); o.z = pk2(sp[4 * 129], sp[5 * 129]); o.w = pk2(sp[6 * 129], sp[7 * 129]);
        *(u32x4*)(t.WT + (size_t)(t.n0 + n) * t.K + t.k0 + kk0) = o; }
}
__device__ __forceinline__ void convert_tiles2(PH_PARAMS, const int set, const int lo1, const int hi1, const int lo2, const int hi2, const int vb, const int nvb) {
    const int n1 = hi1 - lo1, hi = n1 + (hi2 - lo2), lo = 0;
#define CT_IDX(v) ((v) < n1 ? lo1 + (v) : lo2 + ((v) - n1))
    LAS float* T0 = (LAS float*)lds; LAS float* T1 = (LAS float*)(lds + 66048);
    const int it = lo + vb; if (it >= hi) return;
    CTile tc, ta, tb; f32x4 vA[8], vB[8];
    ct_decode(args, ws, set, CT_IDX(it), tc); ct_load(tc, vA, wave, lane);
    __syncthreads();
    ct_put(tc, vA, T0, wave, lane);
    bool hasA = it + nvb < hi, hasB = it + 2 * nvb < hi; ta = tc; tb = tc;
    if (hasA) { ct_decode(args, ws, set, CT_IDX(it + nvb), ta); ct_load(ta, vA, wave, lane); }
    if (hasB) { ct_decode(args, ws, set, CT_IDX(it + 2 * nvb), tb); ct_load(tb, vB, wave, lane); }
    __syncthreads();
    int nx = it + 3 * nvb, cur = 0;
    for (;;) {
        ct_store(tc, cur ? T1 : T0, wave, lane);
        if (!hasA) break;
        ct_put(ta, vA, cur ? T0 : T1, wave, lane); tc = ta;
        hasA = hasB && nx < hi;
        if (hasA) { ct_decode(args, ws, set, CT_IDX(nx), ta); ct_load(ta, vA, wave, lane); }
        nx += nvb;
        __syncthreads(); cur ^= 1;
        ct_store(tc, cur ? T1 : T0, wave, lane);
        if (!hasB) break;
        ct_put(tb, vB, cur ? T0 : T1, wave, lane); tc = tb;
        hasB = hasA && nx < hi;
        if (hasB) { ct_decode(args, ws, set, CT_IDX(nx), tb); ct_load(tb, vB, wave, lane); }
        nx += nvb;
        __syncthreads(); cur ^= 1;
    }
    __syncthreads();
}
#undef CT_IDX
__device__ __forceinline__ void convert_tiles(PH_PARAMS, const int set, const int lo, const int hi, const int vb, const int nvb) { convert_tiles2(PH_CALL(ph), set, lo, hi, 0, 0, vb, nvb); }
__device__ __forceinline__ void ada_items(PH_PARAMS, const int l, const int vb, const int nvb) {
        {
            LAS float* sil = (LAS float*)lds; LAS float* red = (LAS float*)(lds + 5 * 2048 * 4);
            for (int i = tid; i < 5 * 2048; i += 512) { const int r = i >> 11, k = i & 2047; const float v = r < 4 ? c_in[r * 2048 + k] : cctx_in[k]; sil[i] = v / (1.f + expf(-v)); }
            __syncthreads();
            for (int item = vb; item < 128; item += nvb) {
                const int n0 = item * 96, kq = lane >> 3, c4 = (lane & 7) * 4;
                const float* Wp = ada_w + (size_t)l * DM * NADA + n0 + c4;
                f32x4 a[5][3];
#pragma unroll
                for (int r = 0; r < 5; ++r)
#pragma unroll
                    for (int j = 0; j < 3; ++j) a[r][j] = (f32x4){0.f, 0.f, 0.f, 0.f};
                const int kbeg = wave * 256 + kq;
                const float* wp = Wp + (size_t)kbeg * NADA; const LAS float* sp = sil + kbeg;
#define ADA_LOAD(W) do { _Pragma("unroll") for (int u = 0; u < 4; ++u) _Pragma("unroll") for (int j = 0; j < 3; ++j) W[u][j] = __builtin_nontemporal_load((const f32x4*)(wp + (size_t)(8 * u) * NADA + 32 * j)); wp += (size_t)32 * NADA; } while (0)
#define ADA_FMA(W) do { _Pragma("unroll") for (int u = 0; u < 4; ++u) _Pragma("unroll") for (int r = 0; r < 5; ++r) { const float sv = sp[r * 2048 + 8 * u]; \
                        _Pragma("unroll") for (int j = 0; j < 3; ++j) a[r][j] += W[u][j] * sv; } sp += 32; } while (0)
                f32x4 wv0[4][3], wv1[4][3];
                ADA_LOAD(wv0);
#pragma unroll 1
                for (int kk = 0; kk < 8; kk += 2) {
                    ADA_LOAD(wv1);
                    ADA_FMA(wv0);
                    if (kk + 2 < 8) ADA_LOAD(wv0);
                    ADA_FMA(wv1);
                }
#undef ADA_LOAD
#undef ADA_FMA
#pragma unroll
                for (int r = 0; r < 5; ++r)
#pragma unroll
                    for (int j = 0; j < 3; ++j) {
#pragma unroll
                        for (int q = 0; q < 4; ++q) { float v = a[r][j][q]; v += __shfl_xor(v, 8); v += __shfl_xor(v, 16); v += __shfl_xor(v, 32); a[r][j][q] = v; }
                        if (kq == 0) *(LAS f32x4*)(red + (wave * 5 + r) * 96 + 32 * j + c4) = a[r][j]; }
                __syncthreads();
                if (tid < 5 * 96) { const int r = tid / 96, j = tid % 96; float sum = ada_b[l * NADA + n0 + j];
#pragma unroll
                    for (int w = 0; w < 8; ++w) sum += red[(w * 5 + r) * 96 + j];
                    ADA[(size_t)(l * 5 + r) * NADA + n0 + j] = sum; }
                __syncthreads();
            }
            __syncthreads();
        }
}
__device__ __forceinline__ void phase_PREP(PH_PARAMS) {
        if (G == 256) ada_items(PH_CALL(ph), bid >> 7, bid & 127, 128);
        else { ada_items(PH_CALL(ph), 0, bid, G); __syncthreads(); ada_items(PH_CALL(ph), 1, bid, G); }
        asm volatile("s_waitcnt vmcnt(0)" ::: "memory"); __syncthreads();
        if (tid == 0) { __builtin_amdgcn_fence(__ATOMIC_RELEASE, "agent"); asm volatile("s_waitcnt vmcnt(0)" ::: "memory"); __hip_atomic_fetch_add((unsigned*)(ws + WS_CTL + 49152), 1u, __ATOMIC_RELAXED, __HIP_MEMORY_SCOPE_AGENT); }
    for (int i = bid * 512 + tid; i < 32768 + 8192; i += G * 512) ((float*)(ws + WS_RSTDQ))[i] = 0.f;
        for (int i = bid * 512 + tid; i < 2048 * 96; i += G * 512) {
            const int t = i / 96, e = i % 96; const float row = (float)(t >> 6), col = (float)(t & 63);
            float s, c;
            if (e < 64) { const int nf = 32; const int j = e < nf ? e : e - nf; const float inv = exp2f(-(float)j / (float)nf * 13.287712379549449f); const float ang = (e < nf ? row : col) * inv;
                sincos_acc(ang, s, c); RT128[t * 64 + e] = (f32x2){c, s}; }
            else { const int e2 = e - 64; const int nf = 16; const int j = e2 < nf ? e2 : e2 - nf; const float inv = exp2f(-(float)j / (float)nf * 13.287712379549449f); const float ang = (e2 < nf ? row : col) * inv;
                sincos_acc(ang, s, c); RT64[t * 32 + e2] = (f32x2){c, s}; }
        }
        if (G == 256) convert_tiles(PH_CALL(ph), 0, 0, CT_N0 - CT_W_DN, bid, G);
        else convert_tiles(PH_CALL(ph), 0, 0, CT_N0, bid, G);
        if (tid == 0) { unsigned spins = 0; while (__hip_atomic_load((unsigned*)(ws + WS_CTL + 49152), __ATOMIC_RELAXED, __HIP_MEMORY_SCOPE_AGENT) < (unsigned)G) { __builtin_amdgcn_s_sleep(2); if (++spins > (1u << 20)) break; }
            __builtin_amdgcn_fence(__ATOMIC_ACQUIRE, "agent"); asm volatile("s_waitcnt vmcnt(0)" ::: "memory"); }
        __syncthreads();
}
__device__ __forceinline__ void phase_NORM(PH_PARAMS) {
        const int l = (ph == PH_NORM2B); const int nrows = (ph == PH_NORM1) ? MALL : MLAT;
        const float* gvec = (ph == PH_NORM1 ? norm1_g : norm2_g) + l * DM;
        const int shc = (ph == PH_NORM1) ? 0 : 3;
        LAS float* gm = (LAS float*)lds; LAS float* sm = gm + 5 * DM;
        for (int i = tid; i < 5 * DM / 4; i += 512) { const int r = i / (DM / 4), c = (i % (DM / 4)) * 4;
            const float* sh = ADA + (size_t)(l * 5 + r) * NADA + shc * DM; const float* sc = sh + DM;
            *(LAS f32x4*)(gm + r * DM + c) = *(const f32x4*)(gvec + c) * (*(const f32x4*)(sc + c) + 1.0f); *(LAS f32x4*)(sm + r * DM + c) = *(const f32x4*)(sh + c); }
        __syncthreads();
#define NORM_ROW(m_) ((ph == PH_NORM1) ? ((m_) < MLAT ? x_in + (size_t)(m_) * DM : ctx_in + (size_t)((m_) - MLAT) * DM) : X + (size_t)(m_) * DM)
        int m = gw; if (m >= nrows) return;
        f32x4 v[8], vn[8];
        { const float* xrow = NORM_ROW(m);
#pragma unroll
          for (int j = 0; j < 8; ++j) v[j] = ((const f32x4*)xrow)[lane + 64 * j]; }
        for (;;) {
            const int mn = m + NGW; const bool more = mn < nrows;
            if (more) { const float* xn = NORM_ROW(mn);
#pragma unroll
                for (int j = 0; j < 8; ++j) vn[j] = ((const f32x4*)xn)[lane + 64 * j]; }
            const int r = (ph == PH_NORM1 && m >= MLAT) ? 4 : (m >> 11);
            float ss = 0.f;
#pragma unroll
            for (int j = 0; j < 8; ++j) ss += (v[j].x * v[j].x + v[j].y * v[j].y) + (v[j].z * v[j].z + v[j].w * v[j].w);
            const float rstd = 1.0f / sqrtf(wave_sum(ss) * (1.0f / DM) + EPS);
            bf16_t* orow = H + (size_t)m * DM;
#pragma unroll
            for (int j = 0; j < 8; ++j) { const int idx = 4 * (lane + 64 * j);
                const f32x4 y = (v[j] * rstd) * *(const LAS f32x4*)(gm + r * DM + idx) + *(const LAS f32x4*)(sm + r * DM + idx);
                u32x2 w; w.x = pk2(y.x, y.y); w.y = pk2(y.z, y.w); *(u32x2*)(orow + idx) = w; }
            if (!more) break;
#pragma unroll
            for (int j = 0; j < 8; ++j) v[j] = vn[j];
            m = mn;
        }
#undef NORM_ROW
}
__device__ __forceinline__ void phase_FINAL(PH_PARAMS) {
        for (int m = gw; m < MLAT; m += NGW) {
            float* xrow = X + (size_t)m * DM; f32x4 v[8]; float ss = 0.f;
#pragma unroll
            for (int j = 0; j < 8; ++j) { v[j] = ((const f32x4*)xrow)[lane + 64 * j]; ss += (v[j].x * v[j].x + v[j].y * v[j].y) + (v[j].z * v[j].z + v[j].w * v[j].w); }
            const float rstd = 1.0f / sqrtf(wave_sum(ss) * (1.0f / DM) + EPS);
#pragma unroll
            for (int j = 0; j < 8; ++j) { const int idx = 4 * (lane + 64 * j); const f32x4 gg = *(const f32x4*)(final_g + idx); ((f32x4*)xrow)[lane + 64 * j] = v[j] * rstd * gg; }
        }
}
__device__ __forceinline__ void phase_R1(PH_PARAMS) {
        char* ldsg = (char*)lds_raw;
        const int r32 = lane & 31, hi = lane >> 5;
        const int sr = tid >> 4, sc = (tid & 15) * 8;
        u32x4 kq[2][2], vq[2][2];
#define R1_LOAD(item_) do { const int bh_ = (item_) / NCHUNK, ci_ = (item_) % NCHUNK; const int key0_ = ci_ < 2 ? ci_ * 128 : CTX + (ci_ - 2) * 128; \
            const bf16_t* Kp_ = RK + ((size_t)bh_ * NKEY + key0_) * HD; const bf16_t* Vp_ = RV + ((size_t)bh_ * NKEY + key0_) * HD; \
            _Pragma("unroll") for (int tl = 0; tl < 2; ++tl) _Pragma("unroll") for (int hh = 0; hh < 2; ++hh) { const int m_ = 64 * tl + 32 * hh + sr; \
                kq[tl][hh] = *(const u32x4*)(Kp_ + (size_t)m_ * HD + sc); vq[tl][hh] = *(const u32x4*)(Vp_ + (size_t)m_ * HD + sc); } } while (0)
        if (bid < 32 * NCHUNK) R1_LOAD(bid);
        for (int item = bid; item < 32 * NCHUNK; item += G) {
            const int bh = item / NCHUNK, ci = item % NCHUNK, h = bh & 7;
            const float xf = dec_f[h], xb = dec_b[h];
            const float lf2 = -log1pf(expf(-xf)) * 1.4426950408889634f, lb2 = -log1pf(expf(-xb)) * 1.4426950408889634f;
#pragma unroll
            for (int tl = 0; tl < 2; ++tl)
#pragma unroll
                for (int hh = 0; hh < 2; ++hh) { const int row = 32 * hh + sr, m = 64 * tl + row;
                    const u32x4 kv = kq[tl][hh]; const u32x4 vv = vq[tl][hh];
                    const float ff = __builtin_amdgcn_exp2f((float)(127 - m) * lf2), fb = __builtin_amdgcn_exp2f((float)m * lb2);
                    u32x4 vf, vb;
                    vf.x = pk2(bflo(vv.x) * ff, bfhi(vv.x) * ff); vf.y = pk2(bflo(vv.y) * ff, bfhi(vv.y) * ff); vf.z = pk2(bflo(vv.z) * ff, bfhi(vv.z) * ff); vf.w = pk2(bflo(vv.w) * ff, bfhi(vv.w) * ff);
                    vb.x = pk2(bflo(vv.x) * fb, bfhi(vv.x) * fb); vb.y = pk2(bflo(vv.y) * fb, bfhi(vv.y) * fb); vb.z = pk2(bflo(vv.z) * fb, bfhi(vv.z) * fb); vb.w = pk2(bflo(vv.w) * fb, bfhi(vv.w) * fb);
                    const int o = att::v_st(row, sc);
                    *(u32x4*)(ldsg + tl * 16384 + o) = kv; *(u32x4*)(ldsg + 32768 + tl * 16384 + o) = vf; *(u32x4*)(ldsg + 65536 + tl * 16384 + o) = vb; }
            LDS_BAR();
            if (item + G < 32 * NCHUNK) R1_LOAD(item + G);
            const int D0 = wave & 3, eh = wave >> 2;
            const int base = (int)(uintptr_t)ldsg + att::v_rd_base(lane);
            const int kb = base + D0 * 512, fb0 = base + 32768 + (2 * eh) * 512, bb0 = base + 65536 + (2 * eh) * 512;
            f32x16 af0 = {}, af1 = {}, ab0 = {}, ab1 = {};
#define R1_STEP(TL, KS) do { const int off_ = (TL) * 16384; \
                const s16x4 kl = att::tr_read<att::v_rd_off(0, KS, 0)>(kb + off_), kh = att::tr_read<att::v_rd_off(0, KS, 1)>(kb + off_); \
                const s16x4 f0l = att::tr_read<att::v_rd_off(0, KS, 0)>(fb0 + off_), f0h = att::tr_read<att::v_rd_off(0, KS, 1)>(fb0 + off_); \
                const s16x4 f1l = att::tr_read<att::v_rd_off(1, KS, 0)>(fb0 + off_), f1h = att::tr_read<att::v_rd_off(1, KS, 1)>(fb0 + off_); \
                const s16x4 b0l = att::tr_read<att::v_rd_off(0, KS, 0)>(bb0 + off_), b0h = att::tr_read<att::v_rd_off(0, KS, 1)>(bb0 + off_); \
                const s16x4 b1l = att::tr_read<att::v_rd_off(1, KS, 0)>(bb0 + off_), b1h = att::tr_read<att::v_rd_off(1, KS, 1)>(bb0 + off_); \
                asm volatile("s_waitcnt lgkmcnt(0)" ::: "memory"); SBAR(); \
                const bf16x8 ka = PKLH(kl, kh); \
                af0 = __builtin_amdgcn_mfma_f32_32x32x16_bf16(ka, PKLH(f0l, f0h), af0, 0, 0, 0); af1 = __builtin_amdgcn_mfma_f32_32x32x16_bf16(ka, PKLH(f1l, f1h), af1, 0, 0, 0); \
                ab0 = __builtin_amdgcn_mfma_f32_32x32x16_bf16(ka, PKLH(b0l, b0h), ab0, 0, 0, 0); ab1 = __builtin_amdgcn_mfma_f32_32x32x16_bf16(ka, PKLH(b1l, b1h), ab1, 0, 0, 0); } while (0)
            R1_STEP(0, 0); R1_STEP(0, 1); R1_STEP(0, 2); R1_STEP(0, 3); R1_STEP(1, 0); R1_STEP(1, 1); R1_STEP(1, 2); R1_STEP(1, 3);
#undef R1_STEP
            LDS_BAR();
            { char* OT = ldsg + wave * 17408;
#pragma unroll
              for (int r = 0; r < 16; ++r) { const int rr = att::crow(r, hi);
                  *(float*)(OT + rr * 272 + r32 * 4) = af0[r]; *(float*)(OT + rr * 272 + (32 + r32) * 4) = af1[r];
                  *(float*)(OT + 8704 + rr * 272 + r32 * 4) = ab0[r]; *(float*)(OT + 8704 + rr * 272 + (32 + r32) * 4) = ab1[r]; }
              asm volatile("s_waitcnt lgkmcnt(0)" ::: "memory");
              bf16_t* of = KVB + ((size_t)(bh * NCHUNK + ci) * 2 + 0) * 16384 + (size_t)(32 * D0) * 128 + 64 * eh;
#pragma unroll
              for (int dir = 0; dir < 2; ++dir)
#pragma unroll
                  for (int i = 0; i < 8; ++i) { const int row = i * 4 + (lane >> 4), ch = lane & 15;
                      stbf4(of + (size_t)dir * 16384 + row * 128 + ch * 4, *(const f32x4*)(OT + dir * 8704 + row * 272 + ch * 16)); } }
            LDS_BAR();
        }
}
#undef R1_LOAD
__device__ __forceinline__ void phase_R2(PH_PARAMS) {
        for (int it = bid * 512 + tid; it < 64 * 4096; it += G * 512) {
            const int e4 = it & 4095, dir = (it >> 12) & 1, bh = it >> 13, h = bh & 7;
            const float xd = dir ? dec_b[h] : dec_f[h]; const float g128 = expf(128.f * -log1pf(expf(-xd)));
            const bf16_t* kv = KVB + ((size_t)bh * NCHUNK * 2 + dir) * 16384 + 4 * e4;
            bf16_t* st = ST + ((size_t)bh * 16 * 2 + dir) * 16384 + 4 * e4;
            u32x2 a[17];
#pragma unroll
            for (int i = 0; i < 17; ++i) { const int ci = dir == 0 ? i : (i == 0 ? 1 : (i == 1 ? 0 : 19 - i)); a[i] = *(const u32x2*)(kv + (size_t)ci * 32768); }
#define BF4(w) ((f32x4){bflo((w).x), bfhi((w).x), bflo((w).y), bfhi((w).y)})
            f32x4 S = BF4(a[0]) * g128 + BF4(a[1]);
#pragma unroll
            for (int k = 0; k < 16; ++k) { const int c = dir == 0 ? k : 15 - k; stbf4(st + (size_t)c * 32768, S);
                if (k < 15) S = S * g128 + BF4(a[2 + k]); }
#undef BF4
        }
}
__device__ __forceinline__ void phase_ATTN(PH_PARAMS) {
        for (int item = bid; item < 256; item += G) {
            const int xcd = item & 7, slot = item >> 3, bh = xcd * 4 + (slot >> 3), qb = slot & 7, b = bh >> 3, h = bh & 7;
            att::mla_body(QN + ((size_t)bh * SEQ + qb * 256) * HD, QR + ((size_t)bh * SEQ + qb * 256) * DR, KN + (size_t)bh * NKEY * HD, KR + (size_t)b * NKEY * DR, VC + (size_t)bh * NKEY * HD,
                          MIX + ((size_t)(b * SEQ + qb * 256)) * DM + 1024 + h * HD, DM, NKEY, (char*)lds_raw, tid);
            __syncthreads();
        }
}
__device__ __forceinline__ void phase_R3(PH_PARAMS) {
        char* ldsg = (char*)lds_raw;
        const int r32 = lane & 31, hi = lane >> 5;
        const int sr = tid >> 4, sc = (tid & 15) * 8;
        float* part = (float*)(ldsg + 131072);
        for (int item = bid; item < 32 * 16; item += G) {
            const int bh = item >> 4, c = item & 15, b = bh >> 3, h = bh & 7;
            const float xf = dec_f[h], xb = dec_b[h];
            const float lf2 = -log1pf(expf(-xf)) * 1.4426950408889634f, lb2 = -log1pf(expf(-xb)) * 1.4426950408889634f;
            const bf16_t* Kp = RK + ((size_t)bh * NKEY + CTX + c * 128) * HD; const bf16_t* Vp = RV + ((size_t)bh * NKEY + CTX + c * 128) * HD;
            const bf16_t* Sp = ST + (size_t)(bh * 16 + c) * 32768;
            { u32x4 t0[4], t1[4];
#pragma unroll
              for (int q = 0; q < 4; ++q) { const int tl = q >> 1, hh = q & 1; const int row = 32 * hh + sr, m = 64 * tl + row;
                  t0[q] = *(const u32x4*)(Kp + (size_t)m * HD + sc); t1[q] = *(const u32x4*)(Vp + (size_t)m * HD + sc); }
#pragma unroll
              for (int q = 0; q < 4; ++q) { const int tl = q >> 1, hh = q & 1; const int row = 32 * hh + sr;
                  *(u32x4*)(ldsg + tl * 16384 + KSWZ(row, sc * 2)) = t0[q]; *(u32x4*)(ldsg + 32768 + tl * 16384 + att::v_st(row, sc)) = t1[q]; }
              asm volatile("" ::: "memory");
#pragma unroll
              for (int q = 0; q < 8; ++q) { const int tl = q >> 1, hh = q & 1; const int row = 32 * hh + sr, m = 64 * tl + row;
                  if (q < 4) t0[q] = *(const u32x4*)(Sp + (size_t)m * 128 + sc); else t1[q - 4] = *(const u32x4*)(Sp + (size_t)m * 128 + sc); }
#pragma unroll
              for (int q = 0; q < 8; ++q) { const int tl = q >> 1, hh = q & 1; const int row = 32 * hh + sr;
                  *(u32x4*)(ldsg + 65536 + tl * 16384 + att::v_st(row, sc)) = (q < 4) ? t0[q] : t1[q - 4]; }
              asm volatile("" ::: "memory"); }
            const int qw = wave & 3, ch = wave >> 2; int n = 32 * qw + r32;
            asm volatile("" : "+v"(n));
            bf16x8 qr[8];
            { const bf16_t* Qw = RQ + ((size_t)bh * SEQ + c * 128 + n) * HD + hi * 8;
#pragma unroll
              for (int d0 = 0; d0 < 8; ++d0) qr[d0] = *reinterpret_cast<const bf16x8*>(Qw + d0 * 16); }
            __syncthreads();
            f32x16 o0 = {}, o1 = {};
            const int vb = (int)(uintptr_t)ldsg + att::v_rd_base(lane);
#pragma unroll
            for (int tl = 0; tl < 2; ++tl) {
                f32x16 p0 = {}, p1 = {};
                att::qkt128(p0, p1, ldsg + tl * 16384, qr, r32, hi);
#pragma unroll
                for (int r = 0; r < 16; ++r) { const float d0f = (float)(n - (64 * tl + att::crow(r, hi))), d1f = d0f - 32.f;
                    p0[r] *= __builtin_amdgcn_exp2f(fmaxf(d0f, 0.f) * lf2 + fmaxf(-d0f, 0.f) * lb2);
                    p1[r] *= __builtin_amdgcn_exp2f(fmaxf(d1f, 0.f) * lf2 + fmaxf(-d1f, 0.f) * lb2); }
                bf16x8 pa0, pa1, pa2, pa3;
                PK4(p0, 0, pa0); PK4(p0, 8, pa1); PK4(p1, 0, pa2); PK4(p1, 8, pa3);
                const int vt = vb + 32768 + tl * 16384;
                if (ch == 0) { att::pv_one<0>(o0, vt, pa0, pa1, pa2, pa3); att::pv_one<1>(o1, vt, pa0, pa1, pa2, pa3); }
                else { att::pv_one<2>(o0, vt, pa0, pa1, pa2, pa3); att::pv_one<3>(o1, vt, pa0, pa1, pa2, pa3); }
            }
#pragma unroll 1
            for (int dir = 0; dir < 2; ++dir) {
                const float sf = __builtin_amdgcn_exp2f(dir == 0 ? (float)(n + 1) * lf2 : (float)(128 - n) * lb2);
#pragma unroll
                for (int kt = 0; kt < 2; ++kt) {
                    bf16x8 qs[4];
#pragma unroll
                    for (int d0 = 0; d0 < 4; ++d0) { const u32x4 w = *reinterpret_cast<const u32x4*>(&qr[4 * kt + d0]); u32x4 o;
                        o.x = cvtpk(bflo(w.x) * sf, bfhi(w.x) * sf); o.y = cvtpk(bflo(w.y) * sf, bfhi(w.y) * sf); o.z = cvtpk(bflo(w.z) * sf, bfhi(w.z) * sf); o.w = cvtpk(bflo(w.w) * sf, bfhi(w.w) * sf);
                        qs[d0] = *reinterpret_cast<const bf16x8*>(&o); }
                    const int vt = vb + 65536 + (dir * 2 + kt) * 16384;
                    if (ch == 0) { att::pv_one<0>(o0, vt, qs[0], qs[1], qs[2], qs[3]); att::pv_one<1>(o1, vt, qs[0], qs[1], qs[2], qs[3]); }
                    else { att::pv_one<2>(o0, vt, qs[0], qs[1], qs[2], qs[3]); att::pv_one<3>(o1, vt, qs[0], qs[1], qs[2], qs[3]); } }
            }
            float sq[16];
#pragma unroll
            for (int r = 0; r < 16; ++r) { float v = o0[r] * o0[r] + o1[r] * o1[r];
                v += __shfl_xor(v, 1); v += __shfl_xor(v, 2); v += __shfl_xor(v, 4); v += __shfl_xor(v, 8); v += __shfl_xor(v, 16); sq[r] = v; }
            if (r32 == 0) {
#pragma unroll
                for (int r = 0; r < 16; ++r) part[ch * 128 + 32 * qw + att::crow(r, hi)] = sq[r]; }
            __syncthreads();
            { float* OT = (float*)ldsg;
              float* OTb = OT + (32 * qw + 4 * hi) * 132 + 64 * ch + r32; const float* pb = part + 32 * qw + 4 * hi;
              asm volatile("" : "+v"(OTb), "+v"(pb));
#pragma unroll
              for (int r = 0; r < 16; ++r) { const int rc = (r & 3) + 8 * (r >> 2); const float tot = pb[rc] + pb[128 + rc];
                  const float rn = 1.0f / sqrtf(tot * (1.0f / 128.f) + EPS);
                  OTb[rc * 132] = o0[r] * rn; OTb[rc * 132 + 32] = o1[r] * rn; }
              __syncthreads();
              const int orow = tid >> 2, oc0 = (tid & 3) * 32; const size_t grow = (size_t)b * SEQ + c * 128 + orow;
              const bf16_t* gp = RG + grow * 1024 + h * HD + oc0; bf16_t* mp = MIX + grow * DM + h * HD + oc0; const float* op = OT + orow * 132 + oc0;
#pragma unroll
              for (int q = 0; q < 4; ++q) { const u32x4 gw4 = *(const u32x4*)(gp + 8 * q); const f32x4 a = *(const f32x4*)(op + 8 * q), bq = *(const f32x4*)(op + 8 * q + 4);
                  u32x4 w; w.x = pk2(a.x * silu_f(bflo(gw4.x)), a.y * silu_f(bfhi(gw4.x))); w.y = pk2(a.z * silu_f(bflo(gw4.y)), a.w * silu_f(bfhi(gw4.y)));
                  w.z = pk2(bq.x * silu_f(bflo(gw4.z)), bq.y * silu_f(bfhi(gw4.z))); w.w = pk2(bq.z * silu_f(bflo(gw4.w)), bq.w * silu_f(bfhi(gw4.w)));
                  *(u32x4*)(mp + 8 * q) = w; } }
            __syncthreads();
        }
}
__device__ __forceinline__ void phase_POOL(PH_PARAMS) {
    LAS float* Y = (LAS float*)lds;
    const float* gvec = norm1_g + DM; const float* ssq = RSTDX;
    const int c4 = (tid & 63) * 4, rg = tid >> 6;
    u32x2 raw[10]; float q[10]; f32x4 g0, g1;
#define POOL_LOAD(item_) do { const int tt_ = (item_) >> 3, cb_ = (item_) & 7, b_ = tt_ >> 5, t0_ = (tt_ & 31) * 64; \
        _Pragma("unroll") for (int i = 0; i < 10; ++i) { const int t_ = t0_ - 8 + i * 8 + rg; raw[i] = (u32x2){0u, 0u}; q[i] = 1.0f; \
            if (t_ >= 0 && t_ < SEQ) { const size_t row_ = (size_t)b_ * SEQ + t_; raw[i] = *(const u32x2*)(XB + row_ * DM + cb_ * 256 + c4); q[i] = ssq[row_]; } } \
        g0 = *(const f32x4*)(gvec + cb_ * 256 + c4); g1 = *(const f32x4*)(ADA + (size_t)(5 + b_) * NADA + DM + cb_ * 256 + c4); } while (0)
    int item = bid; if (item >= 1024) return;
    POOL_LOAD(item);
    for (;;) {
        const int tt = item >> 3, cb = item & 7, b = tt >> 5, t0 = (tt & 31) * 64, gi = cb >> 1, hw = 1 << gi;
#pragma unroll
        for (int i = 0; i < 10; ++i) { const int lr = i * 8 + rg; const float rs = 1.0f / sqrtf(q[i] * (1.0f / DM) + EPS);
            *(LAS f32x4*)(Y + lr * 256 + c4) = (f32x4){bflo(raw[i].x), bfhi(raw[i].x), bflo(raw[i].y), bfhi(raw[i].y)} * rs; }
        const f32x4 gm = g0 * (g1 + 1.0f);
        LDS_BAR();
        const int nitem = item + G; const bool more = nitem < 1024;
        if (more) POOL_LOAD(nitem);
        const int r0 = rg * 8;
        f32x4 S = {0.f, 0.f, 0.f, 0.f};
        for (int u = -hw; u < hw; ++u) S += *(const LAS f32x4*)(Y + (r0 + 8 + u) * 256 + c4);
#pragma unroll
        for (int r = 0; r < 8; ++r) { const int t = t0 + r0 + r; int lo = t - hw, hi = t + hw; lo = lo < 0 ? 0 : lo; hi = hi > SEQ ? SEQ : hi;
            const f32x4 own = *(const LAS f32x4*)(Y + (r0 + r + 8) * 256 + c4);
            const f32x4 p = (S * (1.0f / (float)(hi - lo)) - own) * gm;
            u32x2 o; o.x = pk2(p.x, p.y); o.y = pk2(p.z, p.w); *(u32x2*)(MIX + ((size_t)b * SEQ + t) * DM + cb * 256 + c4) = o;
            S += *(const LAS f32x4*)(Y + (r0 + r + 8 + hw) * 256 + c4) - *(const LAS f32x4*)(Y + (r0 + r + 8 - hw) * 256 + c4); }
        LDS_BAR();
        if (!more) break;
        item = nitem;
    }
#undef POOL_LOAD
}
__device__ __forceinline__ void phase_GEMM_G1(PH_PARAMS) {
    pg8::Gemm g{H, WIN, DM, DM, DM, 0, 0}; pg8::TileOrder S; S.init(MALL / 256, INP / 256, 1, G, bid); pg8::EpiSplit1 E{ws};
    pg8::gemm_phase<pg8::EpiSplit1, true>(lds, g, S, E, tid);
    if (G == 256 && bid >= 208) convert_tiles(PH_CALL(ph), 0, CT_N0 - CT_W_DN, CT_N0, bid - 208, 48);
}
__device__ __forceinline__ void phase_GEMM_LR(PH_PARAMS) {
    pg8::Gemm g; pg8::TileOrder S; pg8::EpiLowRank E;
    if (ph == PH_G2) { g = pg8::Gemm{CQ, WUQ, QRANK, QRANK, QRANK, 0, 0}; S.init(MLAT / 256, 1536 / 256, 1, G, bid); E = pg8::EpiLowRank{ws, 0}; }
    else { g = pg8::Gemm{CKV, WUKV, KVRANK, KVRANK, KVRANK, 0, 0}; S.init(MALL / 256, 2048 / 256, 1, G, (bid + 64) % G); E = pg8::EpiLowRank{ws, 1}; }
    pg8::gemm_phase<pg8::EpiLowRank, true>(lds, g, S, E, tid);
}
__device__ __forceinline__ void phase_GEMM_UP(PH_PARAMS) {
    const int l = (ph == PH_G8);
    pg8::Gemm g{H, WUP + (size_t)l * FF2 * DM, DM, DM, DM, 0, 0}; pg8::TileOrder S; S.init(MLAT / 256, FF2 / 256, 1, G, bid);
    pg8::EpiConv E{conv_w + (size_t)l * 3 * FF2, conv_b + (size_t)l * FF2, ACT, HALO, (LAS float*)(lds + 131072)};
    pg8::gemm_phase<pg8::EpiConv, true>(lds, g, S, E, tid);
    if (ph == PH_G5) { if (G == 256 && bid >= 128) { convert_tiles(PH_CALL(ph), 1, 0, CT_W_UP, bid - 128, 128); convert_tiles(PH_CALL(ph), 1, CT_W_UP + CT_W_DN, CT_N1, bid - 128, 128);
                                                    }
                       else if (G != 256) convert_tiles(PH_CALL(ph), 1, 0, CT_N1, bid, G); }
    if (ph == PH_G8 && G == 256 && bid >= 128) convert_tiles(PH_CALL(ph), 1, CT_W_UP, CT_W_UP + CT_W_DN, bid - 128, 128);
}
__device__ __forceinline__ void conv_fixup(PH_PARAMS, const int pm) {
    const int l = (ph == PH_G9); const float* cw = conv_w + (size_t)l * 3 * FF2; const float* cb = conv_b + (size_t)l * FF2;
    const int pmm = pm & 7;
    for (int idx = tid; idx < 2 * (FF / 4); idx += 512) {
        const int which = idx / (FF / 4), f = (idx % (FF / 4)) * 4; const int cd = 256 * (f >> 7) + (f & 127);
        const float* hup; const float* hcur; const float* hdn; bool zup = false, zdn = false;
        if (which == 0) { hup = HALO + (size_t)((pm - 1) * 4 + 3) * FF2; hcur = HALO + (size_t)(pm * 4 + 0) * FF2; hdn = HALO + (size_t)(pm * 4 + 1) * FF2; zup = (pmm == 0); if (zup) hup = hcur; }
        else { hup = HALO + (size_t)(pm * 4 + 2) * FF2; hcur = HALO + (size_t)(pm * 4 + 3) * FF2; hdn = HALO + (size_t)((pm + 1) * 4 + 0) * FF2; zdn = (pmm == 7); if (zdn) hdn = hcur; }
        f32x4 up[2];
#pragma unroll
        for (int bj = 0; bj < 2; ++bj) { const int c = cd + bj * 128; const float* p = cw + bj * FF + f;
            f32x4 vu = *(const f32x4*)(hup + c), vc = *(const f32x4*)(hcur + c), vd = *(const f32x4*)(hdn + c);
            if (zup) vu = (f32x4){0.f, 0.f, 0.f, 0.f}; if (zdn) vd = (f32x4){0.f, 0.f, 0.f, 0.f};
            up[bj] = *(const f32x4*)(cb + bj * FF + f) + *(const f32x4*)p * vu + *(const f32x4*)(p + FF2) * vc + *(const f32x4*)(p + 2 * FF2) * vd; }
        const f32x4 a = up[0], gt = up[1];
        u32x2 w; w.x = pk2(a.x * silu_f(gt.x), a.y * silu_f(gt.y)); w.y = pk2(a.z * silu_f(gt.z), a.w * silu_f(gt.w));
        *(u32x2*)(ACT + (size_t)(pm * 256 + (which ? 255 : 0)) * FF + f) = w;
    }
}
__device__ __forceinline__ void phase_GEMM_RES(PH_PARAMS) {
    pg8::Gemm g{ACT, WDN, FF, FF, FF, 0, 0}; pg8::TileOrder S; S.init(MLAT / 256, DM / 256, 1, G, bid); pg8::EpiResid E{XB, XB, ADA + 5 * DM, nullptr, 0, RSTDX};
    { pg8::Unit uu; for (int i = 0; S.next(i, uu); ++i) conv_fixup(args, ws, lds, lds_raw, tid, lane, wave, bid, G, gw, NGW, ph, uu.pm);
        asm volatile("s_waitcnt vmcnt(0)" ::: "memory"); __syncthreads(); }
    pg8::gemm_phase<pg8::EpiResid, false>(lds, g, S, E, tid);
}
__device__ __forceinline__ void phase_GEMM_POOL(PH_PARAMS) {
    using namespace pg8;
    TileOrder S; S.init(MLAT / 256, 2, 4, G, bid);
    const bf16_t* xb = XB; const float* ssq = RSTDX; const float* gvec = norm1_g + DM; const float* sc1 = ADA + 5 * NADA + DM; const bf16_t* Wp = WPOOL;
    constexpr int SA0 = 0, SB0 = 32768, YOFF = 98304, RSD = YOFF + 272 * 128, GMV = RSD + 272 * 4;
    static_assert(GMV + 512 * 4 <= 147456 - 256, "pool GEMM LDS map");
#define PGP_BAR asm volatile("s_waitcnt lgkmcnt(0)\n\ts_barrier" ::: "memory")
#define PGP_ISSUE_B(kt_) do { const int slot_ = (kt_) & 1; \
        _Pragma("unroll") for (int h_ = 0; h_ < 2; ++h_) _Pragma("unroll") for (int i_ = 0; i_ < 2; ++i_) \
            __builtin_amdgcn_global_load_lds((const unsigned*)(cB + (size_t)h_ * (128 * 512 * 2) + (size_t)(kt_) * 128 + voffB[i_]), (LAS unsigned*)(lds + SB0 + slot_ * 32768 + h_ * 16384 + ldsw + i_ * 8192), 16, 0, 0); } while (0)
#define PGP_ISSUE_Y(kt_) do { \
        _Pragma("unroll") for (int q_ = 0; q_ < 5; ++q_) { const int iq_ = wid + 8 * q_; if (iq_ < 34) { int t_ = t0 - 8 + iq_ * 8 + (lane >> 3); t_ = t_ < 0 ? 0 : (t_ > SEQ - 1 ? SEQ - 1 : t_); \
            __builtin_amdgcn_global_load_lds((const unsigned*)(xrow0 + (size_t)t_ * DM + (kt_) * 64 + (lane & 7) * 8), (LAS unsigned*)(lds + YOFF + iq_ * 1024), 16, 0, 0); } } } while (0)
    Unit cur;
    for (int ui = 0; S.next(ui, cur); ++ui) {
        int tq = threadIdx.x; asm volatile("" : "+v"(tq));
        const int wid = __builtin_amdgcn_readfirstlane(tq >> 6), lane = tq & 63, wr = wid >> 2, wc = wid & 3, fr = lane & 15, fq = lane >> 4;
        unsigned voffB[2];
#pragma unroll
        for (int i = 0; i < 2; ++i) { int R, C; stage_rc(tq * 16 + i * 8192, R, C); const int Rb = (R & ~31) + perm32(R & 31); voffB[i] = (unsigned)(Rb * 512 + C) * 2u; }
        const unsigned ldsw = (unsigned)wid * 1024u;
        const int aoff = lds_byte(wr * 64 + fr, fq * 8), boff = lds_byte(wc * 32 + fr, fq * 8);
        const int cg = tq & 15, seg = tq >> 4;
        const int b = cur.pm >> 3, t0 = (cur.pm & 7) * 256, hw = 1 << cur.g, kc0 = cur.g * 512;
        const bf16_t* xrow0 = xb + (size_t)b * SEQ * DM + kc0;
        const char* cB = (const char*)(Wp + (size_t)cur.g * 512 * 512 + (size_t)cur.pn * 256 * 512);
        PGP_ISSUE_Y(0); PGP_ISSUE_B(0);
        if (tq < 272) { const int t = t0 - 8 + tq; float rs = 0.f; if (t >= 0 && t < SEQ) rs = 1.0f / sqrtf(ssq[(size_t)b * SEQ + t] * (1.0f / DM) + EPS); *(LAS float*)(lds + RSD + tq * 4) = rs; }
        *(LAS float*)(lds + GMV + tq * 4) = gvec[kc0 + tq] * (sc1[(size_t)b * NADA + kc0 + tq] + 1.0f);
        f32x4 acc[2][2][4][2];
#pragma unroll
        for (int a = 0; a < 2; ++a)
#pragma unroll
            for (int bb = 0; bb < 2; ++bb)
#pragma unroll
                for (int m = 0; m < 4; ++m)
#pragma unroll
                    for (int n = 0; n < 2; ++n) acc[a][bb][m][n] = (f32x4){0.f, 0.f, 0.f, 0.f};
#pragma unroll 1
        for (int kt = 0; kt < 8; ++kt) {
            asm volatile("s_waitcnt vmcnt(0)" ::: "memory"); PGP_BAR;
            if (kt + 1 < 8) PGP_ISSUE_B(kt + 1);
            {   const LAS char* Yb = (const LAS char*)(lds + YOFF + cg * 8); const LAS float* rsd = (const LAS float*)(lds + RSD);
                const int r0 = seg * 8;
                const f32x4 gm = *(const LAS f32x4*)(lds + GMV + (kt * 64 + cg * 4) * 4);
                f32x4 Sv = {0.f, 0.f, 0.f, 0.f};
                for (int u = -hw; u < hw; ++u) Sv += pgp_y(Yb, rsd, r0 + 8 + u);
                LAS unsigned char* arow = lds + SA0 + (r0 >> 7) * 16384 + lds_byte(r0 & 127, cg * 4);
                const LAS char* yq = Yb + (r0 + 8) * 128; const LAS float* rq = rsd + r0 + 8;
#pragma unroll 1
                for (int r = 0; r < 8; ++r) { const int t = t0 + r0 + r; int lo = t - hw, hi = t + hw; lo = lo < 0 ? 0 : lo; hi = hi > SEQ ? SEQ : hi;
                    const f32x4 own = pgp_y(yq, rq, 0);
                    const f32x4 p = (Sv * __builtin_amdgcn_rcpf((float)(hi - lo)) - own) * gm;
                    u32x2 o; o.x = pk2(p.x, p.y); o.y = pk2(p.z, p.w);
                    *(LAS u32x2*)arow = o;
                    Sv += pgp_y(yq, rq, hw) - pgp_y(yq, rq, -hw);
                    arow += 64; yq += 128; rq += 1; }
            }
            PGP_BAR;
            if (kt + 1 < 8) PGP_ISSUE_Y(kt + 1);
            {   const int sb = SB0 + (kt & 1) * 32768; bf16x8 At[4][2], B0[2][2], B1[2][2];
#pragma unroll
                for (int n = 0; n < 2; ++n)
#pragma unroll
                    for (int k = 0; k < 2; ++k) { B0[n][k] = *(const LAS bf16x8*)(lds + sb + boff + n * 2048 + k * 1024); B1[n][k] = *(const LAS bf16x8*)(lds + sb + 16384 + boff + n * 2048 + k * 1024); }
#pragma unroll
                for (int ai = 0; ai < 2; ++ai) {
#pragma unroll
                    for (int m = 0; m < 4; ++m)
#pragma unroll
                        for (int k = 0; k < 2; ++k) At[m][k] = *(const LAS bf16x8*)(lds + SA0 + ai * 16384 + aoff + m * 2048 + k * 1024);
                    asm volatile("s_waitcnt lgkmcnt(0)" ::: "memory");
#pragma unroll
                    for (int m = 0; m < 4; ++m)
#pragma unroll
                        for (int n = 0; n < 2; ++n)
#pragma unroll
                            for (int k = 0; k < 2; ++k) { acc[ai][0][m][n] = __builtin_amdgcn_mfma_f32_16x16x32_bf16(B0[n][k], At[m][k], acc[ai][0][m][n], 0, 0, 0);
                                                          acc[ai][1][m][n] = __builtin_amdgcn_mfma_f32_16x16x32_bf16(B1[n][k], At[m][k], acc[ai][1][m][n], 0, 0, 0); }
                }
            }
        }
        asm volatile("s_waitcnt vmcnt(0)" ::: "memory"); PGP_BAR;
        {
            const EpiResidNorm E{nullptr, XB, XB2, ADA + 5 * NADA + 2 * DM, pool_scale, 512, norm2_g + DM, ADA + 5 * NADA + 3 * DM, ADA + 5 * NADA + 4 * DM, H, nullptr,
                                 (float*)(ws + WS_SLOTS), (unsigned*)(ws + WS_CTL + 16384) + 32 * 64};
            E.fused(acc, cur, wr, wc, fr, fq, lds, wid, lane); }
        asm volatile("s_waitcnt vmcnt(0)" ::: "memory"); PGP_BAR;
    }
#undef PGP_BAR
#undef PGP_ISSUE_B
#undef PGP_ISSUE_Y
}
__device__ __forceinline__ void phase_GEMM_RN(PH_PARAMS) {
    pg8::Gemm g; pg8::TileOrder S; pg8::EpiResidNorm E;
    float* slots = (float*)(ws + WS_SLOTS); unsigned* cntb = (unsigned*)(ws + WS_CTL + 16384);
    if (ph == PH_G4) { g = pg8::Gemm{MIX, WOUT, DM, DM, DM, 0, 0}; S.init(MLAT / 256, DM / 256, 1, G, bid);
        E = pg8::EpiResidNorm{x_in, nullptr, XB, ADA + 2 * DM, nullptr, 0, norm2_g, ADA + 3 * DM, ADA + 4 * DM, H, nullptr, slots, cntb}; }
    else if (ph == PH_G7) { return; }
    else { g = pg8::Gemm{ACT, WDN + (size_t)DM * FF, FF, FF, FF, 0, 0}; S.init(MLAT / 256, DM / 256, 1, G, bid);
        E = pg8::EpiResidNorm{nullptr, XB2, nullptr, ADA + 5 * NADA + 5 * DM, nullptr, 0, final_g, nullptr, nullptr, nullptr, X, slots, cntb + 64 * 64}; }
    if (ph == PH_G9) { pg8::Unit uu; for (int i = 0; S.next(i, uu); ++i) conv_fixup(args, ws, lds, lds_raw, tid, lane, wave, bid, G, gw, NGW, ph, uu.pm);
        asm volatile("s_waitcnt vmcnt(0)" ::: "memory"); __syncthreads(); }
    pg8::gemm_phase<pg8::EpiResidNorm, false>(lds, g, S, E, tid);
}
__global__ void __launch_bounds__(512, 2) mega(Args args) {
    extern __shared__ __attribute__((aligned(16))) unsigned char lds_raw[];
    LAS unsigned char* lds = (LAS unsigned char*)lds_raw;
    const int G = gridDim.x, bid = blockIdx.x;
    const int NGW = G * 8;
#define PH_LOCALS int tid_ = threadIdx.x; asm volatile("" : "+v"(tid_)); const int tid = tid_, lane = tid & 63, wave = __builtin_amdgcn_readfirstlane(tid >> 6), gw = bid * 8 + wave; (void)lane; (void)gw;
    unsigned char* ws = args.ws;
    const int lo = args.ph_lo, hi = args.ph_hi;
    volatile LAS unsigned* MISC = (volatile LAS unsigned*)(lds + MISC_OFF);
    if (threadIdx.x < 64) MISC[threadIdx.x] = 0u;
    __syncthreads();
    XcdBarrier bar; bar.bar = (unsigned*)(ws + WS_CTL); bar.x = 0; bar.st = nullptr;
    if (hi - lo > 1) bar = xcd_barrier_post((unsigned*)(ws + WS_CTL), MISC + 8);
#define IN(k) (EN(k) && lo <= (k) && (k) < hi)
#define SEAM(k) do { if ((k) + 1 < hi) xcd_barrier(bar); else __syncthreads(); } while (0)
    if (IN(PH_PREP)) { { PH_LOCALS phase_PREP(PH_CALL(PH_PREP)); } { PH_LOCALS phase_NORM(PH_CALL(PH_NORM1)); } SEAM(PH_NORM1); }
    if (IN(PH_G1)) { PH_LOCALS phase_GEMM_G1(PH_CALL(PH_G1)); SEAM(PH_G1); }
    if (IN(PH_G2)) { { PH_LOCALS phase_GEMM_LR(PH_CALL(PH_G2)); } { PH_LOCALS phase_GEMM_LR(PH_CALL(PH_G3)); } __syncthreads(); { PH_LOCALS phase_R1(PH_CALL(PH_R1)); } SEAM(PH_G2); }
    if (IN(PH_R2)) { { PH_LOCALS phase_R2(PH_CALL(PH_R2)); }
        asm volatile("s_waitcnt vmcnt(0)" ::: "memory"); __syncthreads();
        if (threadIdx.x == 0) { __builtin_amdgcn_fence(__ATOMIC_RELEASE, "agent"); asm volatile("s_waitcnt vmcnt(0)" ::: "memory"); __hip_atomic_fetch_add((unsigned*)(ws + WS_CTL + 49152 + 256), 1u, __ATOMIC_RELAXED, __HIP_MEMORY_SCOPE_AGENT); }
        { PH_LOCALS phase_ATTN(PH_CALL(PH_ATTN)); }
        if (threadIdx.x == 0) { unsigned spins = 0; while (__hip_atomic_load((unsigned*)(ws + WS_CTL + 49152 + 256), __ATOMIC_RELAXED, __HIP_MEMORY_SCOPE_AGENT) < (unsigned)G) { __builtin_amdgcn_s_sleep(2); if (++spins > (1u << 20)) break; }
            __builtin_amdgcn_fence(__ATOMIC_ACQUIRE, "agent"); asm volatile("s_waitcnt vmcnt(0)" ::: "memory"); }
        __syncthreads();
        { PH_LOCALS phase_R3(PH_CALL(PH_R3)); }
        SEAM(PH_R3); }
    if (IN(PH_G4)) { PH_LOCALS phase_GEMM_RN(PH_CALL(PH_G4)); SEAM(PH_G4); }
    if (IN(PH_G5)) { PH_LOCALS phase_GEMM_UP(PH_CALL(PH_G5)); if (REP(PH_G5)) { __syncthreads(); phase_GEMM_UP(PH_CALL(PH_G5)); } SEAM(PH_G5); }
    if (IN(PH_G6)) { PH_LOCALS phase_GEMM_RES(PH_CALL(PH_G6)); SEAM(PH_G6); }
    if (IN(PH_G7)) { PH_LOCALS phase_GEMM_POOL(PH_CALL(PH_G7)); SEAM(PH_G7); }
    if (IN(PH_G8)) { PH_LOCALS phase_GEMM_UP(PH_CALL(PH_G8)); if (REP(PH_G8)) { __syncthreads(); phase_GEMM_UP(PH_CALL(PH_G8)); } SEAM(PH_G8); }
    if (IN(PH_G9)) { PH_LOCALS phase_GEMM_RN(PH_CALL(PH_G9)); }
}

extern "C" void kernel_launch(void* const* d_in, const int* in_sizes, int n_in, void* d_out, int out_size, void* d_ws, size_t ws_size, hipStream_t stream) {
    static int ok = 0;
    if (ok == 0) {
        if (n_in != 23 || out_size != MLAT * DM || ws_size < WS_END) { fprintf(stderr, "kernel_launch: unexpected shapes: n_in %d out %d ws %zu (need %zu)\n", n_in, out_size, ws_size, (size_t)WS_END); ok = -1; return; }
        if (hipFuncSetAttribute((const void*)mega, hipFuncAttributeMaxDynamicSharedMemorySize, LDS_BYTES) != hipSuccess) { fprintf(stderr, "kernel_launch: hipFuncSetAttribute failed\n"); ok = -1; return; }
        int dev = 0, cus = 0, per_cu = 0;
        if (hipGetDevice(&dev) != hipSuccess || hipDeviceGetAttribute(&cus, hipDeviceAttributeMultiprocessorCount, dev) != hipSuccess ||
            hipOccupancyMaxActiveBlocksPerMultiprocessor(&per_cu, (const void*)mega, 512, LDS_BYTES) != hipSuccess || per_cu < 1 || (long)cus * per_cu < 256) {
            fprintf(stderr, "kernel_launch: the 256-workgroup persistent grid is not resident on this device (CUs %d, workgroups per CU %d); nothing launched\n", cus, per_cu); ok = -1; return; }
        ok = 1;
    }
    if (ok < 0) return;
    Args a{};
    for (int i = 0; i < 23; ++i) a.in[i] = (const float*)d_in[i];
    a.out = (float*)d_out; a.ws = (unsigned char*)d_ws;
    if (hipMemsetAsync((char*)d_ws + WS_CTL, 0, CTL_ZERO_BYTES, stream) != hipSuccess) { fprintf(stderr, "kernel_launch: hipMemsetAsync failed\n"); return; }
    a.ph_lo = 0; a.ph_hi = PH_COUNT;
    hipLaunchKernelGGL(mega, dim3(256), dim3(512), LDS_BYTES, stream, a);
    const hipError_t le = hipPeekAtLastError();
    if (le != hipSuccess) fprintf(stderr, "kernel_launch: launch failed: %s\n", hipGetErrorName(le));
}
```

Baseline: 1.562 ms.

## Tune per-phase tile group sizes, merge GEMM waits, hoist norm loads, drop dead code

```diff
diff --git a/kernel.hip b/kernel.hip
--- a/kernel.hip
+++ b/kernel.hip
@@ -99,13 +99,13 @@
 struct Gemm { const bf16_t* A; const bf16_t* Bt; int K, lda, ldb; size_t a_g, b_g; };
 
 struct TileOrder {
-    int nM, nN, nwg, G, c;
-    __device__ void init(int nM_, int nN_, int nG_, int G_, int c_) { nM = nM_; nN = nN_; nwg = nM_ * nN_ * nG_; G = G_; c = c_; }
+    int nM, nN, nwg, G, c, wgm;
+    __device__ void init(int nM_, int nN_, int nG_, int G_, int c_) { nM = nM_; nN = nN_; nwg = nM_ * nN_ * nG_; G = G_; c = c_; wgm = WGM; }
     __device__ bool next(int i, Unit& u) const {
         const long L = (long)i * G + c; if (L >= nwg) return false;
         int wgid = (int)L; { const int q = nwg / NXCD, r = nwg % NXCD, xcd = wgid % NXCD, off = wgid / NXCD; wgid = (xcd < r ? xcd * (q + 1) : r * (q + 1) + (xcd - r) * q) + off; }
         const int per_g = nM * nN; u.g = wgid / per_g; const int w = wgid % per_g;
-        const int nig = WGM * nN, gid = w / nig, fm = gid * WGM, gsz = (nM - fm) < WGM ? (nM - fm) : WGM;
+        const int nig = wgm * nN, gid = w / nig, fm = gid * wgm, gsz = (nM - fm) < wgm ? (nM - fm) : wgm;
         u.pm = fm + ((w % nig) % gsz); u.pn = (w % nig) / gsz; return true;
     }
 };
@@ -419,6 +419,12 @@
                 asm volatile("" ::: "memory");
             }
         }
+        f32x4 ma[2][2], mb[2][2];
+#pragma unroll
+        for (int bj = 0; bj < 2; ++bj)
+#pragma unroll
+            for (int n = 0; n < 2; ++n) { const int c = col0 + bj * HALF + n * 4; ma[bj][n] = *(const f32x4*)(nw + c); mb[bj][n] = (f32x4){0.f, 0.f, 0.f, 0.f};
+                if (msc) { ma[bj][n] *= (*(const f32x4*)(msc + (size_t)b * NADA + c) + 1.0f); mb[bj][n] = *(const f32x4*)(msh + (size_t)b * NADA + c); } }
         asm volatile("s_waitcnt lgkmcnt(0)" ::: "memory"); __builtin_amdgcn_s_barrier(); asm volatile("" ::: "memory");
         if (tid < 256) { const float tot = (P[tid * 4 + 0] + P[tid * 4 + 1]) + (P[tid * 4 + 2] + P[tid * 4 + 3]);
             __hip_atomic_store(slots + (size_t)(u.pm * BM + tid) * 8 + tile, tot, __ATOMIC_RELAXED, __HIP_MEMORY_SCOPE_AGENT); }
@@ -436,12 +442,6 @@
             for (int t = 0; t < 8; ++t) tot += __hip_atomic_load(sl + t, __ATOMIC_RELAXED, __HIP_MEMORY_SCOPE_AGENT);
             S[tid] = 1.0f / sqrtf(tot * (1.0f / DM) + EPS); }
         asm volatile("s_waitcnt lgkmcnt(0)" ::: "memory"); __builtin_amdgcn_s_barrier(); asm volatile("" ::: "memory");
-        f32x4 ma[2][2], mb[2][2];
-#pragma unroll
-        for (int bj = 0; bj < 2; ++bj)
-#pragma unroll
-            for (int n = 0; n < 2; ++n) { const int c = col0 + bj * HALF + n * 4; ma[bj][n] = *(const f32x4*)(nw + c); mb[bj][n] = (f32x4){0.f, 0.f, 0.f, 0.f};
-                if (msc) { ma[bj][n] *= (*(const f32x4*)(msc + (size_t)b * NADA + c) + 1.0f); mb[bj][n] = *(const f32x4*)(msh + (size_t)b * NADA + c); } }
 #pragma unroll
         for (int ai = 0; ai < 2; ++ai)
 #pragma unroll
@@ -509,13 +509,13 @@
             const char* a2 = last ? nA : cA + (size_t)(t + 2) * kstep; const char* b2 = last ? nB : cB + (size_t)(t + 2) * kstep;
             const char* a3 = a2 + kstep; const char* b3 = b2 + kstep;
             PG8_LDB(B0, 0, 0); PG8_LDB(B1, 0, 1); PG8_SCHED; PG8_LDA(At, 0, 0); PG8_STAGE(PG8_SA(1, 1), a1 + hstepA, voffA);
-            PG8_WAIT_L(0); PG8_BAR; PG8_MMA(0, 0, At, B0); PG8_MMA(0, 1, At, B1); PG8_SCHED; PG8_WAIT_V(8); PG8_BAR; PG8_SCHED;
+            PG8_WAIT_VL8; PG8_BAR; PG8_MMA(0, 0, At, B0); PG8_MMA(0, 1, At, B1); PG8_BAR; PG8_SCHED;
             PG8_STAGE(PG8_SA(0, 0), a2, voffA); PG8_SCHED; PG8_LDA(At, 0, 1); PG8_STAGE(PG8_SB(0, 0), b2, voffB); PG8_STAGE(PG8_SB(0, 1), b2 + hstepB, voffB);
-            PG8_WAIT_L(0); PG8_BAR; PG8_MMA(1, 0, At, B0); PG8_MMA(1, 1, At, B1); PG8_SCHED; PG8_WAIT_V(8); PG8_BAR; PG8_SCHED;
+            PG8_WAIT_VL8; PG8_BAR; PG8_MMA(1, 0, At, B0); PG8_MMA(1, 1, At, B1); PG8_BAR; PG8_SCHED;
             PG8_LDB(B0, 1, 0); PG8_LDB(B1, 1, 1); PG8_SCHED; PG8_LDA(At, 1, 0); PG8_STAGE(PG8_SA(0, 1), a2 + hstepA, voffA);
-            PG8_WAIT_L(0); PG8_BAR; PG8_MMA(0, 0, At, B0); PG8_MMA(0, 1, At, B1); PG8_SCHED; PG8_WAIT_V(8); PG8_BAR; PG8_SCHED;
+            PG8_WAIT_VL8; PG8_BAR; PG8_MMA(0, 0, At, B0); PG8_MMA(0, 1, At, B1); PG8_BAR; PG8_SCHED;
             PG8_STAGE(PG8_SA(1, 0), a3, voffA); PG8_SCHED; PG8_LDA(At, 1, 1); PG8_STAGE(PG8_SB(1, 0), b3, voffB); PG8_STAGE(PG8_SB(1, 1), b3 + hstepB, voffB);
-            PG8_WAIT_L(0); PG8_BAR; PG8_MMA(1, 0, At, B0); PG8_MMA(1, 1, At, B1); PG8_SCHED; PG8_WAIT_V(8); PG8_BAR; PG8_SCHED;
+            PG8_WAIT_VL8; PG8_BAR; PG8_MMA(1, 0, At, B0); PG8_MMA(1, 1, At, B1); PG8_BAR; PG8_SCHED;
         }
         if constexpr (ALIGN_EPI) { if (wr == 0) PG8_BAR; }
         if constexpr (!Epi::AFTER_DRAIN) E(acc, cur, wr, wc, fr, fq);
@@ -772,37 +772,6 @@
 #define REP(p) (((REPMASK) >> (p)) & 1u)
 enum Phase { PH_PREP = 0, PH_NORM1, PH_G1, PH_SPLIT1, PH_G2, PH_G3, PH_SPLIT2, PH_R1, PH_R2, PH_ATTN, PH_R3, PH_G4, PH_NORM2A, PH_G5, PH_CONVA, PH_G6,
              PH_RSTD, PH_POOL, PH_G7, PH_NORM2B, PH_G8, PH_CONVB, PH_G9, PH_FINAL, PH_COUNT };
-
-__device__ __forceinline__ int map_col(int id, int n) {
-    if (id == 0) return n;
-    if (id == 1) { if (n < 2048) { const int j = n & 127; return (n & ~127) + (j >> 1) + (j & 1) * 64; } if (n < 4864) return n; if (n < INC) { const int j = n - 4864; return 4864 + (j >> 1) + (j & 1) * 32; } return -1; }
-    if (id == 2) { if (n < 1024) return (n >> 7) * 192 + (n & 127); const int j = n - 1024, h = j >> 6, jj = j & 63; return h * 192 + 128 + (jj >> 1) + (jj & 1) * 32; }
-    if (id == 3) { if (n < 1024) return (n >> 7) * 256 + (n & 127); const int j = n - 1024; return (j >> 7) * 256 + 128 + (j & 127); }
-    return ((n >> 7) & 1) * FF + (n >> 8) * 128 + (n & 127);
-}
-__device__ __forceinline__ bool map_contig(int id, int n0) { return id == 1 ? (n0 >= 2048 && n0 + 32 <= 4864) : (id == 2 ? n0 < 1024 : true); }
-struct TItem { const float* W; bf16_t* WT; const float* ks; int K, N, k0, n0, src; bool fast; };
-__device__ __forceinline__ void titem_load(const TItem& t, f32x4 (&v)[8], int lane) {
-    if (t.fast) { const int kr = lane >> 3, c4 = (lane & 7) * 4;
-#pragma unroll
-        for (int i = 0; i < 8; ++i) v[i] = __builtin_nontemporal_load((const f32x4*)(t.W + (size_t)(t.k0 + 8 * i + kr) * t.N + t.src + c4)); }
-}
-__device__ __forceinline__ void titem_process(const TItem& t, const f32x4 (&v)[8], LAS float* scr, int lane) {
-    if (t.fast) { const int kr = lane >> 3, c4 = (lane & 7) * 4;
-#pragma unroll
-        for (int i = 0; i < 8; ++i) { f32x4 x = v[i]; if (t.ks) x *= t.ks[t.k0 + 8 * i + kr]; LAS float* d = scr + (8 * i + kr) * 33 + c4; d[0] = x.x; d[1] = x.y; d[2] = x.z; d[3] = x.w; }
-    } else {
-#pragma unroll 8
-        for (int i = 0; i < 32; ++i) { const int kk = 2 * i + (lane >> 5); float x = 0.f; if (t.src >= 0) { x = t.W[(size_t)(t.k0 + kk) * t.N + t.src]; if (t.ks) x *= t.ks[t.k0 + kk]; } scr[kk * 33 + (lane & 31)] = x; }
-    }
-    asm volatile("s_waitcnt lgkmcnt(0)" ::: "memory");
-    const int c = lane & 7;
-#pragma unroll
-    for (int j = 0; j < 4; ++j) { const int n = (lane >> 3) + 8 * j; const LAS float* sp = scr + (8 * c) * 33 + n;
-        u32x4 o; o.x = pk2(sp[0 * 33], sp[1 * 33]); o.y = pk2(sp[2 * 33], sp[3 * 33]); o.z = pk2(sp[4 * 33], sp[5 * 33]); o.w = pk2(sp[6 * 33], sp[7 * 33]);
-        *(u32x4*)(t.WT + (size_t)(t.n0 + n) * t.K + t.k0 + 8 * c) = o; }
-    asm volatile("s_waitcnt lgkmcnt(0)" ::: "memory");
-}
 
 
 #define x_in (args.in[0])
@@ -869,32 +838,6 @@
 #define PH_CALL(p) args, ws, lds, lds_raw, tid, lane, wave, bid, G, gw, NGW, (p)
 constexpr int CV_I0 = 32 * 160, CV_I1 = 8 * 48, CV_I2 = 4 * 64, CV_I3 = 32 * 64, CV_I4 = 32 * 352, CV_I6 = 88 * 64, CV_I8 = 8 * 16;
 constexpr int CV_N0 = CV_I0 + CV_I1 + CV_I2 + CV_I3 + CV_I4 + CV_I6, CV_N1 = CV_I4 + CV_I6 + 4 * CV_I8;
-__device__ __forceinline__ void convert_weights(PH_PARAMS, const int set, const int lo, const int hi, const int vw, const int nvw) {
-    LAS float* scr = (LAS float*)(lds + wave * 16896);
-    auto decode = [&](int it) -> TItem {
-        TItem t; int r = it, nblk, id;
-        if (set == 0) {
-            if (r < CV_I0) { t.W = w_in; t.K = DM; t.N = INC; t.WT = WIN; t.ks = nullptr; nblk = 160; id = 1; }
-            else if ((r -= CV_I0) < CV_I1) { t.W = w_uq; t.K = QRANK; t.N = 1536; t.WT = WUQ; t.ks = qn_g; nblk = 48; id = 2; }
-            else if ((r -= CV_I1) < CV_I2) { t.W = w_ukv; t.K = KVRANK; t.N = 2048; t.WT = WUKV; t.ks = kvn_g; nblk = 64; id = 3; }
-            else if ((r -= CV_I2) < CV_I3) { t.W = w_out; t.K = DM; t.N = DM; t.WT = WOUT; t.ks = nullptr; nblk = 64; id = 0; }
-            else if ((r -= CV_I3) < CV_I4) { t.W = w_up; t.K = DM; t.N = FF2; t.WT = WUP; t.ks = nullptr; nblk = 352; id = 4; }
-            else { r -= CV_I4; t.W = w_down; t.K = FF; t.N = DM; t.WT = WDN; t.ks = nullptr; nblk = 64; id = 0; }
-        } else {
-            if (r < CV_I4) { t.W = w_up + (size_t)DM * FF2; t.K = DM; t.N = FF2; t.WT = WUP + (size_t)FF2 * DM; t.ks = nullptr; nblk = 352; id = 4; }
-            else if ((r -= CV_I4) < CV_I6) { t.W = w_down + (size_t)FF * DM; t.K = FF; t.N = DM; t.WT = WDN + (size_t)DM * FF; t.ks = nullptr; nblk = 64; id = 0; }
-            else { r -= CV_I6; const int gi = r / CV_I8; r %= CV_I8; t.W = pool_w + (size_t)gi * 512 * 512; t.K = 512; t.N = 512; t.WT = WPOOL + (size_t)gi * 512 * 512; t.ks = nullptr; nblk = 16; id = 0; }
-        }
-        t.k0 = 64 * (r / nblk); t.n0 = 32 * (r % nblk); t.fast = map_contig(id, t.n0); t.src = map_col(id, t.fast ? t.n0 : t.n0 + (lane & 31));
-        return t; };
-    for (int it = lo + vw; it < hi; it += 2 * nvw) {
-        const bool hb = it + nvw < hi;
-        const TItem ta = decode(it), tb = decode(hb ? it + nvw : it);
-        f32x4 va[8], vb[8];
-        titem_load(ta, va, lane); if (hb) titem_load(tb, vb, lane);
-        titem_process(ta, va, scr, lane); if (hb) titem_process(tb, vb, scr + 2112, lane);
-    }
-}
 
 constexpr int CT_W_IN = 16 * 40, CT_W_UQ = 4 * 12, CT_W_UKV = 2 * 16, CT_W_OUT = 16 * 16, CT_W_UP = 16 * 88, CT_W_DN = 44 * 16, CT_POOL = 4 * 4;
 constexpr int CT_N0 = CT_W_IN + CT_W_UQ + CT_W_UKV + CT_W_OUT + CT_W_UP + CT_W_DN, CT_N1 = CT_W_UP + CT_W_DN + 4 * CT_POOL;
@@ -1080,16 +1023,6 @@
         }
 #undef NORM_ROW
 }
-__device__ __forceinline__ void phase_FINAL(PH_PARAMS) {
-        for (int m = gw; m < MLAT; m += NGW) {
-            float* xrow = X + (size_t)m * DM; f32x4 v[8]; float ss = 0.f;
-#pragma unroll
-            for (int j = 0; j < 8; ++j) { v[j] = ((const f32x4*)xrow)[lane + 64 * j]; ss += (v[j].x * v[j].x + v[j].y * v[j].y) + (v[j].z * v[j].z + v[j].w * v[j].w); }
-            const float rstd = 1.0f / sqrtf(wave_sum(ss) * (1.0f / DM) + EPS);
-#pragma unroll
-            for (int j = 0; j < 8; ++j) { const int idx = 4 * (lane + 64 * j); const f32x4 gg = *(const f32x4*)(final_g + idx); ((f32x4*)xrow)[lane + 64 * j] = v[j] * rstd * gg; }
-        }
-}
 __device__ __forceinline__ void phase_R1(PH_PARAMS) {
         char* ldsg = (char*)lds_raw;
         const int r32 = lane & 31, hi = lane >> 5;
@@ -1264,41 +1197,6 @@
             __syncthreads();
         }
 }
-__device__ __forceinline__ void phase_POOL(PH_PARAMS) {
-    LAS float* Y = (LAS float*)lds;
-    const float* gvec = norm1_g + DM; const float* ssq = RSTDX;
-    const int c4 = (tid & 63) * 4, rg = tid >> 6;
-    u32x2 raw[10]; float q[10]; f32x4 g0, g1;
-#define POOL_LOAD(item_) do { const int tt_ = (item_) >> 3, cb_ = (item_) & 7, b_ = tt_ >> 5, t0_ = (tt_ & 31) * 64; \
-        _Pragma("unroll") for (int i = 0; i < 10; ++i) { const int t_ = t0_ - 8 + i * 8 + rg; raw[i] = (u32x2){0u, 0u}; q[i] = 1.0f; \
-            if (t_ >= 0 && t_ < SEQ) { const size_t row_ = (size_t)b_ * SEQ + t_; raw[i] = *(const u32x2*)(XB + row_ * DM + cb_ * 256 + c4); q[i] = ssq[row_]; } } \
-        g0 = *(const f32x4*)(gvec + cb_ * 256 + c4); g1 = *(const f32x4*)(ADA + (size_t)(5 + b_) * NADA + DM + cb_ * 256 + c4); } while (0)
-    int item = bid; if (item >= 1024) return;
-    POOL_LOAD(item);
-    for (;;) {
-        const int tt = item >> 3, cb = item & 7, b = tt >> 5, t0 = (tt & 31) * 64, gi = cb >> 1, hw = 1 << gi;
-#pragma unroll
-        for (int i = 0; i < 10; ++i) { const int lr = i * 8 + rg; const float rs = 1.0f / sqrtf(q[i] * (1.0f / DM) + EPS);
-            *(LAS f32x4*)(Y + lr * 256 + c4) = (f32x4){bflo(raw[i].x), bfhi(raw[i].x), bflo(raw[i].y), bfhi(raw[i].y)} * rs; }
-        const f32x4 gm = g0 * (g1 + 1.0f);
-        LDS_BAR();
-        const int nitem = item + G; const bool more = nitem < 1024;
-        if (more) POOL_LOAD(nitem);
-        const int r0 = rg * 8;
-        f32x4 S = {0.f, 0.f, 0.f, 0.f};
-        for (int u = -hw; u < hw; ++u) S += *(const LAS f32x4*)(Y + (r0 + 8 + u) * 256 + c4);
-#pragma unroll
-        for (int r = 0; r < 8; ++r) { const int t = t0 + r0 + r; int lo = t - hw, hi = t + hw; lo = lo < 0 ? 0 : lo; hi = hi > SEQ ? SEQ : hi;
-            const f32x4 own = *(const LAS f32x4*)(Y + (r0 + r + 8) * 256 + c4);
-            const f32x4 p = (S * (1.0f / (float)(hi - lo)) - own) * gm;
-            u32x2 o; o.x = pk2(p.x, p.y); o.y = pk2(p.z, p.w); *(u32x2*)(MIX + ((size_t)b * SEQ + t) * DM + cb * 256 + c4) = o;
-            S += *(const LAS f32x4*)(Y + (r0 + r + 8 + hw) * 256 + c4) - *(const LAS f32x4*)(Y + (r0 + r + 8 - hw) * 256 + c4); }
-        LDS_BAR();
-        if (!more) break;
-        item = nitem;
-    }
-#undef POOL_LOAD
-}
 __device__ __forceinline__ void phase_GEMM_G1(PH_PARAMS) {
     pg8::Gemm g{H, WIN, DM, DM, DM, 0, 0}; pg8::TileOrder S; S.init(MALL / 256, INP / 256, 1, G, bid); pg8::EpiSplit1 E{ws};
     pg8::gemm_phase<pg8::EpiSplit1, true>(lds, g, S, E, tid);
@@ -1306,13 +1204,13 @@
 }
 __device__ __forceinline__ void phase_GEMM_LR(PH_PARAMS) {
     pg8::Gemm g; pg8::TileOrder S; pg8::EpiLowRank E;
-    if (ph == PH_G2) { g = pg8::Gemm{CQ, WUQ, QRANK, QRANK, QRANK, 0, 0}; S.init(MLAT / 256, 1536 / 256, 1, G, bid); E = pg8::EpiLowRank{ws, 0}; }
-    else { g = pg8::Gemm{CKV, WUKV, KVRANK, KVRANK, KVRANK, 0, 0}; S.init(MALL / 256, 2048 / 256, 1, G, (bid + 64) % G); E = pg8::EpiLowRank{ws, 1}; }
+    if (ph == PH_G2) { g = pg8::Gemm{CQ, WUQ, QRANK, QRANK, QRANK, 0, 0}; S.init(MLAT / 256, 1536 / 256, 1, G, bid); S.wgm = 4; E = pg8::EpiLowRank{ws, 0}; }
+    else { g = pg8::Gemm{CKV, WUKV, KVRANK, KVRANK, KVRANK, 0, 0}; S.init(MALL / 256, 2048 / 256, 1, G, (bid + 64) % G); S.wgm = 9; E = pg8::EpiLowRank{ws, 1}; }
     pg8::gemm_phase<pg8::EpiLowRank, true>(lds, g, S, E, tid);
 }
 __device__ __forceinline__ void phase_GEMM_UP(PH_PARAMS) {
     const int l = (ph == PH_G8);
-    pg8::Gemm g{H, WUP + (size_t)l * FF2 * DM, DM, DM, DM, 0, 0}; pg8::TileOrder S; S.init(MLAT / 256, FF2 / 256, 1, G, bid);
+    pg8::Gemm g{H, WUP + (size_t)l * FF2 * DM, DM, DM, DM, 0, 0}; pg8::TileOrder S; S.init(MLAT / 256, FF2 / 256, 1, G, bid); S.wgm = 4;
     pg8::EpiConv E{conv_w + (size_t)l * 3 * FF2, conv_b + (size_t)l * FF2, ACT, HALO, (LAS float*)(lds + 131072)};
     pg8::gemm_phase<pg8::EpiConv, true>(lds, g, S, E, tid);
     if (ph == PH_G5) { if (G == 256 && bid >= 128) { convert_tiles(PH_CALL(ph), 1, 0, CT_W_UP, bid - 128, 128); convert_tiles(PH_CALL(ph), 1, CT_W_UP + CT_W_DN, CT_N1, bid - 128, 128);
@@ -1340,7 +1238,7 @@
     }
 }
 __device__ __forceinline__ void phase_GEMM_RES(PH_PARAMS) {
-    pg8::Gemm g{ACT, WDN, FF, FF, FF, 0, 0}; pg8::TileOrder S; S.init(MLAT / 256, DM / 256, 1, G, bid); pg8::EpiResid E{XB, XB, ADA + 5 * DM, nullptr, 0, RSTDX};
+    pg8::Gemm g{ACT, WDN, FF, FF, FF, 0, 0}; pg8::TileOrder S; S.init(MLAT / 256, DM / 256, 1, G, bid); S.wgm = 4; pg8::EpiResid E{XB, XB, ADA + 5 * DM, nullptr, 0, RSTDX};
     { pg8::Unit uu; for (int i = 0; S.next(i, uu); ++i) conv_fixup(args, ws, lds, lds_raw, tid, lane, wave, bid, G, gw, NGW, ph, uu.pm);
         asm volatile("s_waitcnt vmcnt(0)" ::: "memory"); __syncthreads(); }
     pg8::gemm_phase<pg8::EpiResid, false>(lds, g, S, E, tid);
@@ -1360,6 +1258,7 @@
             __builtin_amdgcn_global_load_lds((const unsigned*)(xrow0 + (size_t)t_ * DM + (kt_) * 64 + (lane & 7) * 8), (LAS unsigned*)(lds + YOFF + iq_ * 1024), 16, 0, 0); } } } while (0)
     Unit cur;
     for (int ui = 0; S.next(ui, cur); ++ui) {
+        if (G == 256) { const int xcd = bid & 7, off = bid >> 3; cur.pm = 4 * xcd + (off & 3); cur.pn = (off >> 2) & 1; cur.g = off >> 3; }
         int tq = threadIdx.x; asm volatile("" : "+v"(tq));
         const int wid = __builtin_amdgcn_readfirstlane(tq >> 6), lane = tq & 63, wr = wid >> 2, wc = wid & 3, fr = lane & 15, fq = lane >> 4;
         unsigned voffB[2];
@@ -1441,10 +1340,10 @@
 __device__ __forceinline__ void phase_GEMM_RN(PH_PARAMS) {
     pg8::Gemm g; pg8::TileOrder S; pg8::EpiResidNorm E;
     float* slots = (float*)(ws + WS_SLOTS); unsigned* cntb = (unsigned*)(ws + WS_CTL + 16384);
-    if (ph == PH_G4) { g = pg8::Gemm{MIX, WOUT, DM, DM, DM, 0, 0}; S.init(MLAT / 256, DM / 256, 1, G, bid);
+    if (ph == PH_G4) { g = pg8::Gemm{MIX, WOUT, DM, DM, DM, 0, 0}; S.init(MLAT / 256, DM / 256, 1, G, bid); S.wgm = 4;
         E = pg8::EpiResidNorm{x_in, nullptr, XB, ADA + 2 * DM, nullptr, 0, norm2_g, ADA + 3 * DM, ADA + 4 * DM, H, nullptr, slots, cntb}; }
     else if (ph == PH_G7) { return; }
-    else { g = pg8::Gemm{ACT, WDN + (size_t)DM * FF, FF, FF, FF, 0, 0}; S.init(MLAT / 256, DM / 256, 1, G, bid);
+    else { g = pg8::Gemm{ACT, WDN + (size_t)DM * FF, FF, FF, FF, 0, 0}; S.init(MLAT / 256, DM / 256, 1, G, bid); S.wgm = 4;
         E = pg8::EpiResidNorm{nullptr, XB2, nullptr, ADA + 5 * NADA + 5 * DM, nullptr, 0, final_g, nullptr, nullptr, nullptr, X, slots, cntb + 64 * 64}; }
     if (ph == PH_G9) { pg8::Unit uu; for (int i = 0; S.next(i, uu); ++i) conv_fixup(args, ws, lds, lds_raw, tid, lane, wave, bid, G, gw, NGW, ph, uu.pm);
         asm volatile("s_waitcnt vmcnt(0)" ::: "memory"); __syncthreads(); }
```

Measured after the change: 1.548 ms. No clear change (-0.9%).
